# Kernel tuning notes

Measured on AMD Instinct MI355X. Metric: run time of the kernel, lower is better.

The kernel has to match this reference:

```python
"""One layer of a hybrid diffusion / flow-matching backbone over latent tokens.

Parallel head groups (Hymba-style): a single combined input projection feeds two
token mixers that read the same adaLN-modulated RMSNorm input:
  * group A: multi-head latent attention (low-rank compressed q and kv, decoupled
    rotary key carrying 2-D axial grid positions),
  * group B: bidirectional HGRN2 gated linear recurrence with state expansion
    (chunkwise form, one scan per direction with its own forget-gate parameters
    and lower bound, summed).
Their head-group outputs are concatenated into one output projection. A dense
SwiGLU FFN is the channel mixer. Context tokens are an un-noised prefix through
the same weights (modulated by c_ctx); they read only context, latent tokens
read context + latent.

Inputs:  x (BATCH, SEQ, D_MODEL), c (BATCH, D_MODEL), ctx (BATCH, CTX_LEN, D_MODEL),
         c_ctx (D_MODEL,), plus per-layer weights.
Output:  latent stream (BATCH, SEQ, D_MODEL).
"""
import jax, jax.numpy as jnp
from jax import lax
import numpy as np

D_MODEL = 1024
BATCH = 8
SEQ = 4096
DEPTH = 1

GRID_W = 64
CTX_LEN = 256
EPS = 1e-6
ROPE_THETA = 10000.0
V_HEAD_DIM = 128
QK_NOPE_DIM = 128
QK_ROPE_DIM = 64
Q_LORA_RANK = 256
KV_LORA_RANK = 256
MLA_HEADS = D_MODEL // (2 * V_HEAD_DIM)
MLA_WIDTH = MLA_HEADS * V_HEAD_DIM
QK_HEAD_DIM = QK_NOPE_DIM + QK_ROPE_DIM
Q_BLOCK = 128
HGRN_KEY_DIM = 128
HGRN_VAL_DIM = 128
HGRN_HEADS = D_MODEL // (2 * HGRN_VAL_DIM)
HGRN_WIDTH = HGRN_HEADS * HGRN_KEY_DIM
CHUNK = 64
MIX_WIDTH = MLA_WIDTH + HGRN_HEADS * HGRN_VAL_DIM
IN_SIZES = (Q_LORA_RANK, KV_LORA_RANK, QK_ROPE_DIM,
            HGRN_WIDTH, HGRN_WIDTH, HGRN_WIDTH, HGRN_WIDTH, HGRN_WIDTH)
IN_COLS = sum(IN_SIZES)
D_FF = -(-8 * D_MODEL // (3 * 256)) * 256


def rmsnorm(x, g):
    x32 = x.astype(jnp.float32)
    y = x32 * lax.rsqrt(jnp.mean(x32 * x32, axis=-1, keepdims=True) + EPS)
    return (y * g.astype(jnp.float32)).astype(x.dtype)


def modulate(h, shift, scale):
    return h * (1.0 + scale) + shift


def axial_rope_2d(n):
    """cos/sin (n, QK_ROPE_DIM//2): first half of the frequencies for the row axis, second for the column axis."""
    rows = n // GRID_W
    row = jnp.broadcast_to(jnp.arange(rows)[:, None], (rows, GRID_W)).reshape(n)
    col = jnp.broadcast_to(jnp.arange(GRID_W)[None, :], (rows, GRID_W)).reshape(n)
    axis_dim = QK_ROPE_DIM // 2
    inv = 1.0 / (ROPE_THETA ** (jnp.arange(0, axis_dim, 2, dtype=jnp.float32) / axis_dim))
    ang = jnp.concatenate([row.astype(jnp.float32)[:, None] * inv,
                           col.astype(jnp.float32)[:, None] * inv], axis=-1)
    return jnp.cos(ang), jnp.sin(ang)


def apply_rope(x, cos, sin):
    """x (..., n, [H,] QK_ROPE_DIM); rotate-half separately within the row half and the column half."""
    if x.ndim == 4:
        cos, sin = cos[:, None, :], sin[:, None, :]
    nf = QK_ROPE_DIM // 4
    x32 = x.astype(jnp.float32)
    outs = []
    for a in range(2):
        xa = x32[..., a * 2 * nf:(a + 1) * 2 * nf]
        c, s = cos[..., a * nf:(a + 1) * nf], sin[..., a * nf:(a + 1) * nf]
        x1, x2 = xa[..., :nf], xa[..., nf:]
        outs.append(jnp.concatenate([x1 * c - x2 * s, x2 * c + x1 * s], axis=-1))
    return jnp.concatenate(outs, axis=-1).astype(x.dtype)


def attend_blocks(q, k, v):
    """Bidirectional softmax attention, 128-query blocks. q (B,N,H,dq), k (B,M,H,dq), v (B,M,H,dv)."""
    B, N, H, dq = q.shape
    nb = N // Q_BLOCK
    scale = 1.0 / float(np.sqrt(dq))
    qb = jnp.moveaxis(q.reshape(B, nb, Q_BLOCK, H, dq), 1, 0)

    def one(qblk):
        s = jnp.einsum('bqhd,bkhd->bhqk', qblk, k).astype(jnp.float32) * scale
        p = jax.nn.softmax(s, axis=-1).astype(v.dtype)
        return jnp.einsum('bhqk,bkhd->bqhd', p, v)

    o = lax.map(one, qb)
    return jnp.moveaxis(o, 0, 1).reshape(B, N, H, v.shape[-1])


def gla_chunked(q, k, v, log_f, s0):
    """HGRN2 recurrence S_t = diag(f_t) S_{t-1} + k_t v_t^T, o_t = S_t^T q_t, chunkwise.
    q, k, log_f (B,T,H,dk); v (B,T,H,dv); s0 (B,H,dk,dv). Returns (final state, o)."""
    B, T, H, dk = q.shape
    dv = v.shape[-1]
    nc = T // CHUNK

    def to_chunks(t):
        return jnp.moveaxis(t.reshape(B, nc, CHUNK, H, t.shape[-1]), 1, 0)

    mask = jnp.tril(jnp.ones((CHUNK, CHUNK), dtype=bool))

    def step(S, inp):
        qc, kc, vc, gc = inp
        b = jnp.cumsum(gc, axis=1)
        b_ref = b[:, CHUNK // 2 - 1][:, None]
        b_last = b[:, -1]
        o_inter = jnp.einsum('bchk,bhkv->bchv', qc * jnp.exp(b), S)
        A = jnp.einsum('bthk,bshk->bhts', qc * jnp.exp(b - b_ref), kc * jnp.exp(b_ref - b))
        A = jnp.where(mask, A, 0.0)
        o_intra = jnp.einsum('bhts,bshv->bthv', A, vc)
        S_new = jnp.exp(b_last)[..., None] * S + jnp.einsum(
            'bshk,bshv->bhkv', kc * jnp.exp(b_last[:, None] - b), vc)
        return S_new, o_inter + o_intra

    s_fin, o = lax.scan(step, s0, (to_chunks(q), to_chunks(k), to_chunks(v), to_chunks(log_f)))
    return s_fin, jnp.moveaxis(o, 0, 1).reshape(B, T, H, dv)


def scan_direction(q, k, v, log_f, s0, reverse):
    if reverse:
        q, k, v, log_f = (jnp.flip(t, axis=1) for t in (q, k, v, log_f))
    s_fin, o = gla_chunked(q, k, v, log_f, s0)
    if reverse:
        o = jnp.flip(o, axis=1)
    return s_fin, o


def token_mixer(h_lat, h_ctx, cos, sin, layer, w_in, g_qn, w_uq, g_kvn, w_ukv,
                lb_fwd, lb_bwd, g_on, w_out, with_ctx_out):
    """Parallel head groups: MLA group + bidirectional HGRN2 group, one in / one out projection."""
    B, N, _ = h_lat.shape
    L = h_ctx.shape[1]
    offs = [int(v) for v in np.cumsum(IN_SIZES)[:-1]]
    cq_l, ckv_l, kpe_l, hq_l, hi_l, hg_l, ff_l, fb_l = jnp.split(h_lat @ w_in, offs, axis=-1)
    cq_c, ckv_c, kpe_c, hq_c, hi_c, hg_c, ff_c, fb_c = jnp.split(h_ctx @ w_in, offs, axis=-1)

    def mla_q(cq, n):
        q = (rmsnorm(cq, g_qn) @ w_uq).reshape(B, n, MLA_HEADS, QK_HEAD_DIM)
        return q[..., :QK_NOPE_DIM], q[..., QK_NOPE_DIM:]

    def mla_kv(ckv, n):
        kv = (rmsnorm(ckv, g_kvn) @ w_ukv).reshape(B, n, MLA_HEADS, QK_NOPE_DIM + V_HEAD_DIM)
        return kv[..., :QK_NOPE_DIM], kv[..., QK_NOPE_DIM:]

    def full_k(k_nope, k_pe, n):
        k_pe = jnp.broadcast_to(k_pe[:, :, None, :], (B, n, MLA_HEADS, QK_ROPE_DIM))
        return jnp.concatenate([k_nope, k_pe], axis=-1)

    qn_l, qr_l = mla_q(cq_l, N)
    q_lat = jnp.concatenate([qn_l, apply_rope(qr_l, cos, sin)], axis=-1)
    kn_l, v_l = mla_kv(ckv_l, N)
    k_lat = full_k(kn_l, apply_rope(kpe_l, cos, sin), N)
    kn_c, v_c = mla_kv(ckv_c, L)
    k_ctx = full_k(kn_c, kpe_c, L)
    K = jnp.concatenate([k_ctx, k_lat], axis=1)
    V = jnp.concatenate([v_c, v_l], axis=1)
    o_mla_lat = attend_blocks(q_lat, K, V).reshape(B, N, MLA_WIDTH)

    def heads(t, n):
        return t.astype(jnp.float32).reshape(B, n, HGRN_HEADS, HGRN_KEY_DIM)

    def gates(fraw, lb_tab, n):
        lb = jnp.cumsum(jax.nn.softmax(lb_tab.astype(jnp.float32), axis=0), axis=0)[layer]
        f = lb + (1.0 - lb) * jax.nn.sigmoid(fraw.astype(jnp.float32))
        return heads(1.0 - f, n), heads(jnp.log(f), n)

    s0 = jnp.zeros((B, HGRN_HEADS, HGRN_KEY_DIM, HGRN_VAL_DIM), jnp.float32)
    q_hl, v_hl = heads(hq_l, N), heads(hi_l, N)
    q_hc, v_hc = heads(hq_c, L), heads(hi_c, L)
    o_h_lat = 0.0
    o_h_ctx = 0.0
    for fr_l, fr_c, lb_tab, rev in ((ff_l, ff_c, lb_fwd, False), (fb_l, fb_c, lb_bwd, True)):
        k_c, lf_c = gates(fr_c, lb_tab, L)
        s_ctx, o_c = scan_direction(q_hc, k_c, v_hc, lf_c, s0, rev)
        k_l, lf_l = gates(fr_l, lb_tab, N)
        _, o_l = scan_direction(q_hl, k_l, v_hl, lf_l, s_ctx, rev)
        o_h_lat = o_h_lat + o_l
        o_h_ctx = o_h_ctx + o_c

    def hgrn_out(o, hg, n):
        o = rmsnorm(o, g_on).astype(hg.dtype).reshape(B, n, HGRN_HEADS * HGRN_VAL_DIM)
        return o * jax.nn.silu(hg)

    lat_out = jnp.concatenate([o_mla_lat, hgrn_out(o_h_lat, hg_l, N)], axis=-1) @ w_out
    if not with_ctx_out:
        return lat_out, None
    qn_c, qr_c = mla_q(cq_c, L)
    q_ctx = jnp.concatenate([qn_c, qr_c], axis=-1)
    o_mla_ctx = attend_blocks(q_ctx, k_ctx, v_c).reshape(B, L, MLA_WIDTH)
    ctx_out = jnp.concatenate([o_mla_ctx, hgrn_out(o_h_ctx, hg_c, L)], axis=-1) @ w_out
    return lat_out, ctx_out


def swiglu(h, w_gate, w_up, w_down):
    return (jax.nn.silu(h @ w_gate) * (h @ w_up)) @ w_down


def setup_inputs(seed: int = 0) -> dict:
    key = jax.random.key(seed)
    ks = jax.random.split(key, 24)

    def nrm(k, shape, scale):
        return jax.random.normal(k, shape, jnp.float32) * scale

    def gain(k, shape):
        return 1.0 + nrm(k, shape, 0.05)

    return {
        "x": nrm(ks[0], (BATCH, SEQ, D_MODEL), 1.0),
        "c": nrm(ks[1], (BATCH, D_MODEL), 1.0),
        "ctx": nrm(ks[2], (BATCH, CTX_LEN, D_MODEL), 1.0),
        "c_ctx": nrm(ks[3], (D_MODEL,), 1.0),
        "w_mod": nrm(ks[4], (DEPTH, D_MODEL, 6 * D_MODEL), 0.5 * D_MODEL ** -0.5),
        "b_mod": nrm(ks[5], (DEPTH, 6 * D_MODEL), 0.02),
        "g_norm_mix": gain(ks[6], (DEPTH, D_MODEL)),
        "g_norm_ffn": gain(ks[7], (DEPTH, D_MODEL)),
        "w_in": nrm(ks[8], (DEPTH, D_MODEL, IN_COLS), D_MODEL ** -0.5),
        "g_q_norm": gain(ks[9], (DEPTH, Q_LORA_RANK)),
        "w_uq": nrm(ks[10], (DEPTH, Q_LORA_RANK, MLA_HEADS * QK_HEAD_DIM), Q_LORA_RANK ** -0.5),
        "g_kv_norm": gain(ks[11], (DEPTH, KV_LORA_RANK)),
        "w_ukv": nrm(ks[12], (DEPTH, KV_LORA_RANK, MLA_HEADS * (QK_NOPE_DIM + V_HEAD_DIM)), KV_LORA_RANK ** -0.5),
        "lb_fwd": nrm(ks[13], (DEPTH + 1, HGRN_WIDTH), 0.1),
        "lb_bwd": nrm(ks[14], (DEPTH + 1, HGRN_WIDTH), 0.1),
        "g_hgrn_norm": gain(ks[15], (DEPTH, HGRN_VAL_DIM)),
        "w_out": nrm(ks[16], (DEPTH, MIX_WIDTH, D_MODEL), MIX_WIDTH ** -0.5),
        "w_gate": nrm(ks[17], (DEPTH, D_MODEL, D_FF), D_MODEL ** -0.5),
        "w_up": nrm(ks[18], (DEPTH, D_MODEL, D_FF), D_MODEL ** -0.5),
        "w_down": nrm(ks[19], (DEPTH, D_FF, D_MODEL), D_FF ** -0.5),
        "g_final": gain(ks[20], (D_MODEL,)),
    }


def reference(x, c, ctx, c_ctx, w_mod, b_mod, g_norm_mix, g_norm_ffn, w_in, g_q_norm, w_uq,
              g_kv_norm, w_ukv, lb_fwd, lb_bwd, g_hgrn_norm, w_out, w_gate, w_up, w_down, g_final):
    N = x.shape[1]
    cos, sin = axial_rope_2d(N)
    for layer in range(DEPTH):
        mod = jax.nn.silu(c) @ w_mod[layer] + b_mod[layer]
        sh1, sc1, gt1, sh2, sc2, gt2 = jnp.split(mod[:, None, :], 6, axis=-1)
        mod_c = jax.nn.silu(c_ctx) @ w_mod[layer] + b_mod[layer]
        csh1, csc1, cgt1, csh2, csc2, cgt2 = jnp.split(mod_c, 6, axis=-1)
        update_ctx = layer < DEPTH - 1

        h = modulate(rmsnorm(x, g_norm_mix[layer]), sh1, sc1)
        hc = modulate(rmsnorm(ctx, g_norm_mix[layer]), csh1, csc1)
        mix_lat, mix_ctx = token_mixer(h, hc, cos, sin, layer, w_in[layer], g_q_norm[layer],
                                       w_uq[layer], g_kv_norm[layer], w_ukv[layer],
                                       lb_fwd, lb_bwd, g_hgrn_norm[layer], w_out[layer], update_ctx)
        x = x + gt1 * mix_lat
        h2 = modulate(rmsnorm(x, g_norm_ffn[layer]), sh2, sc2)
        x = x + gt2 * swiglu(h2, w_gate[layer], w_up[layer], w_down[layer])
        if update_ctx:
            ctx = ctx + cgt1 * mix_ctx
            hc2 = modulate(rmsnorm(ctx, g_norm_ffn[layer]), csh2, csc2)
            ctx = ctx + cgt2 * swiglu(hc2, w_gate[layer], w_up[layer], w_down[layer])
    return rmsnorm(x, g_final)
```

## Files before the change

### kernel.hip

```cpp
#include <hip/hip_runtime.h>
#include <hip/hip_cooperative_groups.h>
#include <hip/hip_bf16.h>
#include <cstdio>
#include <cstdint>
namespace cg = cooperative_groups;
namespace pg8 {
#define PG8_LAS __attribute__((address_space(3)))
typedef unsigned short bf16_t;
typedef short bf16x8 __attribute__((ext_vector_type(8)));
typedef float f32x4 __attribute__((ext_vector_type(4)));
typedef unsigned u32x4 __attribute__((ext_vector_type(4)));
constexpr int BM = 256, BK = 64, HALF = 128, HTB = HALF * BK * 2  , STAGE_BYTES = 8 * HTB, NXCD = 8, WGM = 8;

__host__ __device__ __forceinline__ int lds_byte(int r, int c) { const int st = (r >> 4) * 2 + (c >> 5), rr = r & 15, cc = c & 31, ob = rr * 64 + cc * 2; return st * 1024 + (ob ^ (((ob >> 9) & 1) << 5)); }
__host__ __device__ __forceinline__ void stage_rc(int b, int& R, int& C) { const int st = b / 1024, sb = b % 1024, swz = sb ^ (((sb >> 9) & 1) << 5); R = (st >> 1) * 16 + swz / 64; C = (st & 1) * 32 + (swz % 64) / 2; }
__host__ __device__ __forceinline__ int perm32(int rho) { const int n = rho >> 4, i = rho & 15; return 8 * (i >> 2) + 4 * n + (i & 3); }

struct Unit { int pm, pn; };
struct Gemm { const bf16_t* A; const bf16_t* Bt; int M, N, K; };

struct StaticOrder {
    int nM, nN, nwg, G, c;
    __host__ __device__ void init(int M, int N, int G_, int c_) { nM = M / BM; nN = N / BM; nwg = nM * nN; G = G_; c = c_; }
    __host__ __device__ bool next(int i, Unit& u) const {
        const long L = (long)i * G + c; if (L >= nwg) return false;
        int wgid = (int)L; { const int q = nwg / NXCD, r = nwg % NXCD, xcd = wgid % NXCD, off = wgid / NXCD; wgid = (xcd < r ? xcd * (q + 1) : r * (q + 1) + (xcd - r) * q) + off; }
        const int nig = WGM * nN, gid = wgid / nig, fm = gid * WGM, gsz = (nM - fm) < WGM ? (nM - fm) : WGM;
        u.pm = fm + ((wgid % nig) % gsz); u.pn = (wgid % nig) / gsz; return true;
    }
    __device__ __forceinline__ void a_ready(const Unit&) const {}
    __device__ __forceinline__ void done(const Unit&) const {}
};

__device__ __forceinline__ unsigned cvt_pk_bf16(float lo, float hi) { unsigned r; asm volatile("v_cvt_pk_bf16_f32 %0, %1, %2" : "=v"(r) : "v"(lo), "v"(hi)); return r; }
typedef float f32x2 __attribute__((ext_vector_type(2)));
template <class Epi, class Sched, bool ALIGN_EPI = false, bool SP2 = false>
__device__ __forceinline__ void gemm_phase(PG8_LAS unsigned char* lds, const Gemm g, const Sched& S, const Epi& E) {
    const int tid = threadIdx.x, wid = __builtin_amdgcn_readfirstlane(tid >> 6), lane = tid & 63, wr = wid >> 2, wc = wid & 3, fr = lane & 15, fq = lane >> 4;
    const int K = g.K, nt = K / BK;
    unsigned voffA[2], voffB[2];
#pragma unroll
    for (int i = 0; i < 2; ++i) { int R, C; stage_rc(tid * 16 + i * 8192, R, C); const int Rb = Epi::PERM ? ((R & ~31) + perm32(R & 31)) : R;
        voffA[i] = (unsigned)(R * K + C) * 2u; voffB[i] = (unsigned)(Rb * K + C) * 2u; }
    const size_t kstep = (size_t)(BK * 2);
    const size_t hstep = (size_t)HALF * K * 2;
    const size_t tstep = 2 * hstep;
    const unsigned ldsw = (unsigned)wid * 1024u;
    const int aoff = lds_byte(wr * 64 + fr, fq * 8), boff = lds_byte(wc * 32 + fr, fq * 8);
#define PG8_SA(b, h) (((b) * 2 + (h)) * HTB)
#define PG8_SB(b, h) ((4 + (b) * 2 + (h)) * HTB)
#define PG8_STAGE(bufoff, gbase, voff) do { _Pragma("unroll") for (int _i = 0; _i < 2; ++_i) \
        __builtin_amdgcn_global_load_lds((const unsigned*)((const char*)(gbase) + (voff)[_i]), (PG8_LAS unsigned*)(lds + (bufoff) + ldsw + _i * 8192), 16, 0, 0); } while (0)
#define PG8_LDA(dst, b, h) do { _Pragma("unroll") for (int m = 0; m < 4; ++m) _Pragma("unroll") for (int k = 0; k < 2; ++k) dst[m][k] = *(const PG8_LAS bf16x8*)(lds + PG8_SA(b, h) + aoff + m * 2048 + k * 1024); } while (0)
#define PG8_LDB(dst, b, h) do { _Pragma("unroll") for (int n = 0; n < 2; ++n) _Pragma("unroll") for (int k = 0; k < 2; ++k) dst[n][k] = *(const PG8_LAS bf16x8*)(lds + PG8_SB(b, h) + boff + n * 2048 + k * 1024); } while (0)
#define PG8_MMA(ai, bj, At, Bt) do { __builtin_amdgcn_s_setprio(1); _Pragma("unroll") for (int m = 0; m < 4; ++m) _Pragma("unroll") for (int n = 0; n < 2; ++n) _Pragma("unroll") for (int k = 0; k < 2; ++k) \
        acc[ai][bj][m][n] = __builtin_amdgcn_mfma_f32_16x16x32_bf16(Bt[n][k], At[m][k], acc[ai][bj][m][n], 0, 0, 0); __builtin_amdgcn_s_setprio(0); } while (0)
#define PG8_WAIT_V(n) asm volatile("s_waitcnt vmcnt(" #n ")" ::: "memory")
#define PG8_WAIT_L(n) asm volatile("s_waitcnt lgkmcnt(" #n ")" ::: "memory")
#define PG8_BAR __builtin_amdgcn_s_barrier()
#define PG8_SCHED __builtin_amdgcn_sched_barrier(0)
    Unit cur, nxt; int ui = 0;
    if (!S.next(0, cur)) return;
    f32x4 acc[2][2][4][2];
#pragma unroll
    for (int a = 0; a < 2; ++a)
#pragma unroll
        for (int b = 0; b < 2; ++b)
#pragma unroll
            for (int m = 0; m < 4; ++m)
#pragma unroll
                for (int n = 0; n < 2; ++n) acc[a][b][m][n] = (f32x4){0.f, 0.f, 0.f, 0.f};
    bf16x8 At[4][2], B0[2][2], B1[2][2];
    const char* cA = (const char*)g.A + (size_t)cur.pm * tstep; const char* cB = (const char*)g.Bt + (size_t)cur.pn * tstep;
    S.a_ready(cur);
    if constexpr (SP2) {
        PG8_STAGE(PG8_SB(0, 0), cB, voffB); PG8_STAGE(PG8_SB(0, 1), cB + hstep, voffB); PG8_STAGE(PG8_SA(0, 0), cA, voffA); PG8_STAGE(PG8_SA(0, 1), cA + hstep, voffA);
        if (wr == 1) PG8_BAR;
        PG8_WAIT_V(2); PG8_BAR;
        PG8_STAGE(PG8_SB(1, 0), cB + kstep, voffB); PG8_STAGE(PG8_SA(1, 0), cA + kstep, voffA); PG8_STAGE(PG8_SB(1, 1), cB + hstep + kstep, voffB);
        PG8_WAIT_V(6); PG8_BAR;
    } else {
        PG8_STAGE(PG8_SB(0, 0), cB, voffB); PG8_STAGE(PG8_SA(0, 0), cA, voffA); PG8_STAGE(PG8_SB(0, 1), cB + hstep, voffB); PG8_STAGE(PG8_SA(0, 1), cA + hstep, voffA);
        if (wr == 1) PG8_BAR;
        PG8_WAIT_V(4); PG8_BAR;
        PG8_STAGE(PG8_SB(1, 0), cB + kstep, voffB); PG8_STAGE(PG8_SA(1, 0), cA + kstep, voffA); PG8_STAGE(PG8_SB(1, 1), cB + hstep + kstep, voffB);
        PG8_WAIT_V(6); PG8_BAR;
    }
    for (;;) {
        const bool has_next = S.next(ui + 1, nxt);
        const char* nA = has_next ? (const char*)g.A + (size_t)nxt.pm * tstep : cA; const char* nB = has_next ? (const char*)g.Bt + (size_t)nxt.pn * tstep : cB;
#pragma unroll 1
        for (int t = 0; t < nt; t += 2) {
            const bool last = (t == nt - 2);
            const char* a1 = cA + (size_t)(t + 1) * kstep;
            const char* a2 = last ? nA : cA + (size_t)(t + 2) * kstep; const char* b2 = last ? nB : cB + (size_t)(t + 2) * kstep;
            const char* a3 = a2 + kstep; const char* b3 = b2 + kstep;
            if (last && has_next) S.a_ready(nxt);
            if constexpr (SP2) {
            PG8_LDB(B0, 0, 0); PG8_LDB(B1, 0, 1); PG8_SCHED; PG8_LDA(At, 0, 0); PG8_STAGE(PG8_SA(1, 1), a1 + hstep, voffA);
            PG8_WAIT_V(8); PG8_WAIT_L(0); PG8_BAR; PG8_MMA(0, 0, At, B0); PG8_MMA(0, 1, At, B1); PG8_BAR; PG8_SCHED;
            PG8_LDA(At, 0, 1); PG8_STAGE(PG8_SB(0, 0), b2, voffB); PG8_STAGE(PG8_SB(0, 1), b2 + hstep, voffB); PG8_STAGE(PG8_SA(0, 0), a2, voffA);
            PG8_WAIT_V(8); PG8_WAIT_L(0); PG8_BAR; PG8_MMA(1, 0, At, B0); PG8_MMA(1, 1, At, B1); PG8_BAR; PG8_SCHED;
            PG8_LDB(B0, 1, 0); PG8_LDB(B1, 1, 1); PG8_SCHED; PG8_LDA(At, 1, 0); PG8_STAGE(PG8_SA(0, 1), a2 + hstep, voffA);
            PG8_WAIT_V(8); PG8_WAIT_L(0); PG8_BAR; PG8_MMA(0, 0, At, B0); PG8_MMA(0, 1, At, B1); PG8_BAR; PG8_SCHED;
            PG8_LDA(At, 1, 1); PG8_STAGE(PG8_SB(1, 0), b3, voffB); PG8_STAGE(PG8_SB(1, 1), b3 + hstep, voffB); PG8_STAGE(PG8_SA(1, 0), a3, voffA);
            PG8_WAIT_V(8); PG8_WAIT_L(0); PG8_BAR; PG8_MMA(1, 0, At, B0); PG8_MMA(1, 1, At, B1); PG8_BAR; PG8_SCHED;
            } else {
            PG8_LDB(B0, 0, 0); PG8_SCHED; PG8_LDA(At, 0, 0); PG8_STAGE(PG8_SA(1, 1), a1 + hstep, voffA);
            PG8_WAIT_L(8); PG8_BAR; PG8_WAIT_L(0); PG8_MMA(0, 0, At, B0); PG8_BAR; PG8_SCHED;
            PG8_LDB(B1, 0, 1); PG8_STAGE(PG8_SB(0, 0), b2, voffB);
            PG8_BAR; PG8_WAIT_L(0); PG8_MMA(0, 1, At, B1); PG8_BAR;
            PG8_LDA(At, 0, 1); PG8_STAGE(PG8_SA(0, 0), a2, voffA);
            PG8_BAR; PG8_WAIT_L(0); PG8_MMA(1, 0, At, B0); PG8_BAR; PG8_SCHED;
            PG8_STAGE(PG8_SB(0, 1), b2 + hstep, voffB);
            PG8_WAIT_V(6); PG8_BAR; PG8_MMA(1, 1, At, B1); PG8_BAR;
            PG8_LDB(B0, 1, 0); PG8_SCHED; PG8_LDA(At, 1, 0); PG8_STAGE(PG8_SA(0, 1), a2 + hstep, voffA);
            PG8_WAIT_L(8); PG8_BAR; PG8_WAIT_L(0); PG8_MMA(0, 0, At, B0); PG8_BAR; PG8_SCHED;
            PG8_LDB(B1, 1, 1); PG8_STAGE(PG8_SB(1, 0), b3, voffB);
            PG8_BAR; PG8_WAIT_L(0); PG8_MMA(0, 1, At, B1); PG8_BAR;
            PG8_LDA(At, 1, 1); PG8_STAGE(PG8_SA(1, 0), a3, voffA);
            PG8_BAR; PG8_WAIT_L(0); PG8_MMA(1, 0, At, B0); PG8_BAR; PG8_SCHED;
            PG8_STAGE(PG8_SB(1, 1), b3 + hstep, voffB);
            PG8_WAIT_V(6); PG8_BAR; PG8_MMA(1, 1, At, B1); PG8_BAR;
            }
        }
        if constexpr (ALIGN_EPI) { if (wr == 0) PG8_BAR; }
        if constexpr (!Epi::AFTER_DRAIN) { E(acc, cur, wr, wc, fr, fq); S.done(cur); }
        if (!has_next) break;
#pragma unroll
        for (int a = 0; a < 2; ++a)
#pragma unroll
            for (int b = 0; b < 2; ++b)
#pragma unroll
                for (int m = 0; m < 4; ++m)
#pragma unroll
                    for (int n = 0; n < 2; ++n) acc[a][b][m][n] = (f32x4){0.f, 0.f, 0.f, 0.f};
        cur = nxt; cA = nA; cB = nB; ++ui;
        if constexpr (ALIGN_EPI) { if (wr == 1) PG8_BAR; }
    }
    PG8_WAIT_V(0);
    if constexpr (!ALIGN_EPI) { if (wr == 0) PG8_BAR; }
    PG8_BAR;
    if constexpr (Epi::AFTER_DRAIN) { E.fused(acc, cur, wr, wc, fr, fq, lds, wid, lane); S.done(cur); }
#undef PG8_SA
#undef PG8_SB
#undef PG8_STAGE
#undef PG8_LDA
#undef PG8_LDB
#undef PG8_MMA
#undef PG8_WAIT_V
#undef PG8_WAIT_L
#undef PG8_BAR
#undef PG8_SCHED
}
}

#define LAS __attribute__((address_space(3)))
typedef unsigned short bf16_t;
typedef short bf16x8 __attribute__((ext_vector_type(8)));
typedef short s16x4 __attribute__((ext_vector_type(4)));
typedef float f32x4 __attribute__((ext_vector_type(4)));
typedef float f32x16 __attribute__((ext_vector_type(16)));
typedef unsigned u32x4 __attribute__((ext_vector_type(4)));
typedef unsigned u32x2 __attribute__((ext_vector_type(2)));

constexpr int NB = 8, SEQ = 4096, DM = 1024, CTXL = 256;
constexpr int ML = NB * SEQ, MC = NB * CTXL, MT = ML + MC;
constexpr int NIN = 3136, NINP = 3328, DFF = 2816, KVL = CTXL + SEQ;
constexpr int NCH = 68;
constexpr float EPS = 1e-6f;
constexpr size_t MiB = 1u << 20;
constexpr size_t WS_MOD = 0, WS_LBF = 256 * 1024, WS_LBB = 258 * 1024, WS_RCOS = 260 * 1024, WS_RSIN = 264 * 1024, WS_ROWSS = 512 * 1024;
constexpr size_t WS_WIN = 1 * MiB, WS_WUQ = 8 * MiB, WS_WUKV = 8 * MiB + 512 * 1024, WS_WOUT = 9 * MiB, WS_WGU = 11 * MiB, WS_WDN = 22 * MiB, WS_DG = 28 * MiB;
constexpr size_t WS_A = 32 * MiB;
constexpr size_t WS_CQ = 169 * MiB, WS_CKV = 186 * MiB, WS_HQ = 203 * MiB, WS_HI = 237 * MiB, WS_HG = 271 * MiB, WS_GF = 305 * MiB, WS_GB = 339 * MiB;
constexpr size_t WS_V = 373 * MiB, WS_MIX = 407 * MiB, WS_ACT = 169 * MiB, WS_RSSP = 471 * MiB, WS_BAR = 480 * MiB, WS_END = 481 * MiB;
constexpr int LDS_BYTES = 147456;

__device__ __forceinline__ unsigned f2bf(float f) { unsigned u = __builtin_bit_cast(unsigned, f); return (u + 0x7fffu + ((u >> 16) & 1u)) >> 16; }
__device__ __forceinline__ float bf2f(unsigned h) { return __builtin_bit_cast(float, h << 16); }
typedef __bf16 bf16v2_t __attribute__((ext_vector_type(2)));
__device__ __forceinline__ unsigned pk2(float lo, float hi) { bf16v2_t v; v.x = (__bf16)lo; v.y = (__bf16)hi; return __builtin_bit_cast(unsigned, v); }
__device__ __forceinline__ float wave_sum(float v) {
#pragma unroll
    for (int o = 1; o < 64; o <<= 1) v += __shfl_xor(v, o);
    return v;
}
__device__ __forceinline__ float sigmoidf_(float x) { return 1.f / (1.f + __expf(-x)); }
#define LDS_WAIT() asm volatile("s_waitcnt lgkmcnt(0)" ::: "memory")

struct Args {
    const float *x, *c, *ctx, *c_ctx, *w_mod, *b_mod, *g_mix, *g_ffn, *w_in, *g_qn, *w_uq, *g_kvn, *w_ukv, *lb_fwd, *lb_bwd, *g_on, *w_out, *w_gate, *w_up, *w_down, *g_final;
    float* out; unsigned char* ws; int ph_lo, ph_hi;
};

__device__ __forceinline__ void p0_mod_item(const Args& a, char* ldsc, int item) {
    float* sl = (float*)ldsc;
    float* red = sl + 9216;
    const int tid = threadIdx.x, wave = tid >> 6, lane = tid & 63;
    for (int i = tid; i < 9216; i += 512) { const float v = (i < 8192) ? a.c[i] : a.c_ctx[i - 8192]; sl[i] = v * sigmoidf_(v); }
    __syncthreads();
    float acc[9];
#pragma unroll
    for (int r = 0; r < 9; ++r) acc[r] = 0.f;
    const float* wp = a.w_mod + (size_t)(wave * 128) * 6144 + item * 64 + lane;
#pragma unroll 4
    for (int k = 0; k < 128; ++k) {
        const float w = wp[(size_t)k * 6144];
#pragma unroll
        for (int r = 0; r < 9; ++r) acc[r] += sl[r * 1024 + wave * 128 + k] * w;
    }
#pragma unroll
    for (int r = 0; r < 9; ++r) red[(wave * 9 + r) * 64 + lane] = acc[r];
    __syncthreads();
    float* MOD = (float*)(a.ws + WS_MOD);
    for (int i = tid; i < 576; i += 512) {
        const int r = i >> 6, l = i & 63; float s = 0.f;
#pragma unroll
        for (int w = 0; w < 8; ++w) s += red[(w * 9 + r) * 64 + l];
        MOD[r * 6144 + item * 64 + l] = s + a.b_mod[item * 64 + l];
    }
    __syncthreads();
}
__device__ __forceinline__ void p0_transpose_item(const float* W, int N, bf16_t* WT, int Kd, int drow0, const float* kscale, float* scr, int k0, int n0, int lane) {
#pragma unroll 8
    for (int i = 0; i < 32; ++i) { const int kk = 2 * i + (lane >> 5); float v = W[(size_t)(k0 + kk) * N + n0 + (lane & 31)]; if (kscale) v *= kscale[k0 + kk]; scr[kk * 33 + (lane & 31)] = v; }
    LDS_WAIT(); asm volatile("" ::: "memory");
    const int c = lane & 7;
#pragma unroll
    for (int j = 0; j < 4; ++j) { const int n = (lane >> 3) + 8 * j; const float* s = scr + (8 * c) * 33 + n;
        u32x4 o; o.x = pk2(s[0 * 33], s[1 * 33]); o.y = pk2(s[2 * 33], s[3 * 33]); o.z = pk2(s[4 * 33], s[5 * 33]); o.w = pk2(s[6 * 33], s[7 * 33]);
        *(u32x4*)(WT + (size_t)(drow0 + n) * Kd + k0 + 8 * c) = o; }
    LDS_WAIT(); asm volatile("" ::: "memory");
}
__device__ __forceinline__ void p0_prologue(const Args& a, char* ldsc, int G) {
    const int tid = threadIdx.x, wave = tid >> 6, lane = tid & 63;
    unsigned char* ws = a.ws;
    if (blockIdx.x < 96) p0_mod_item(a, ldsc, blockIdx.x);
    if ((int)blockIdx.x == G - 1) {
        float* LBF = (float*)(ws + WS_LBF); float* LBB = (float*)(ws + WS_LBB);
        LBF[tid] = 1.f / (1.f + __expf(a.lb_fwd[512 + tid] - a.lb_fwd[tid]));
        LBB[tid] = 1.f / (1.f + __expf(a.lb_bwd[512 + tid] - a.lb_bwd[tid]));
        float* RC = (float*)(ws + WS_RCOS); float* RS = (float*)(ws + WS_RSIN);
        for (int i = tid; i < 1024; i += 512) {
            const int pos = i >> 4, fi = i & 15;
            const float inv = exp2f(-(float)fi * (13.287712379549449f / 16.f));
            const float ang = (float)pos * inv;
            const float kq = rintf(ang * 0.15915494309189535f);
            float r = fmaf(-kq, 6.28125f, ang); r = fmaf(-kq, 0.0019353071795864769f, r);
            RC[i] = __cosf(r); RS[i] = __sinf(r);
        }
    }
    { u32x4* pz = (u32x4*)(ws + WS_WIN + (size_t)NIN * 1024 * 2); const u32x4 z = {0u, 0u, 0u, 0u};
      for (int i = blockIdx.x * 512 + tid; i < (NINP - NIN) * 1024 * 2 / 16; i += G * 512) pz[i] = z; }
    float* scr = (float*)(ldsc + wave * 16384);
    const int gw = blockIdx.x * 8 + wave, NGW = G * 8;
    constexpr int I_IN = 16 * 98, I_UQ = 4 * 24, I_UKV = 4 * 32, I_OUT = 16 * 32, I_G = 16 * 88, I_DN = 44 * 32;
    constexpr int NITEMS = I_IN + I_UQ + I_UKV + I_OUT + 2 * I_G + I_DN;
    for (int it = gw; it < NITEMS; it += NGW) {
        int r = it;
        if (r < I_IN) { const int kb = r / 98, nb = r % 98; p0_transpose_item(a.w_in, NIN, (bf16_t*)(ws + WS_WIN), 1024, 32 * nb, nullptr, scr, 64 * kb, 32 * nb, lane); continue; } r -= I_IN;
        if (r < I_UQ) { const int kb = r / 24, nb = r % 24; p0_transpose_item(a.w_uq, 768, (bf16_t*)(ws + WS_WUQ), 256, 32 * nb, a.g_qn, scr, 64 * kb, 32 * nb, lane); continue; } r -= I_UQ;
        if (r < I_UKV) { const int kb = r / 32, nb = r % 32; p0_transpose_item(a.w_ukv, 1024, (bf16_t*)(ws + WS_WUKV), 256, 32 * nb, a.g_kvn, scr, 64 * kb, 32 * nb, lane); continue; } r -= I_UKV;
        if (r < I_OUT) { const int kb = r / 32, nb = r % 32; p0_transpose_item(a.w_out, 1024, (bf16_t*)(ws + WS_WOUT), 1024, 32 * nb, nullptr, scr, 64 * kb, 32 * nb, lane); continue; } r -= I_OUT;
        if (r < 2 * I_G) { const int up = r >= I_G; if (up) r -= I_G; const int kb = r / 88, nb = r % 88, n0 = 32 * nb;
            const int drow = (n0 >> 7) * 256 + (n0 & 127) + (up ? 128 : 0);
            p0_transpose_item(up ? a.w_up : a.w_gate, DFF, (bf16_t*)(ws + WS_WGU), 1024, drow, nullptr, scr, 64 * kb, n0, lane); continue; } r -= 2 * I_G;
        { const int kb = r / 32, nb = r % 32; p0_transpose_item(a.w_down, 1024, (bf16_t*)(ws + WS_WDN), DFF, 32 * nb, nullptr, scr, 64 * kb, 32 * nb, lane); }
    }
}

__device__ __forceinline__ void row_norm_mod_bf16(const float* src, const float* g, const float* sh, const float* sc, bf16_t* dst, int lane) {
    const f32x4* xr = (const f32x4*)src + lane;
    f32x4 v[4]; float s = 0.f;
#pragma unroll
    for (int j = 0; j < 4; ++j) { v[j] = xr[64 * j]; s += (v[j].x * v[j].x + v[j].y * v[j].y) + (v[j].z * v[j].z + v[j].w * v[j].w); }
    const float rstd = rsqrtf(wave_sum(s) * (1.f / 1024.f) + EPS);
    u32x2* o8 = (u32x2*)dst + lane;
#pragma unroll
    for (int j = 0; j < 4; ++j) {
        const f32x4 gg = ((const f32x4*)g)[lane + 64 * j], s1 = ((const f32x4*)sc)[lane + 64 * j], s0 = ((const f32x4*)sh)[lane + 64 * j];
        const f32x4 y = v[j] * rstd * gg * (s1 + 1.f) + s0;
        u32x2 w; w.x = pk2(y.x, y.y); w.y = pk2(y.z, y.w); o8[64 * j] = w;
    }
}
__device__ __forceinline__ void row_norm_f32(float* row, const float* g, int lane) {
    f32x4* xr = (f32x4*)row + lane;
    f32x4 v[4]; float s = 0.f;
#pragma unroll
    for (int j = 0; j < 4; ++j) { v[j] = xr[64 * j]; s += (v[j].x * v[j].x + v[j].y * v[j].y) + (v[j].z * v[j].z + v[j].w * v[j].w); }
    const float rstd = rsqrtf(wave_sum(s) * (1.f / 1024.f) + EPS);
#pragma unroll
    for (int j = 0; j < 4; ++j) { f32x4 o = v[j] * rstd * ((const f32x4*)g)[lane + 64 * j];
#ifdef SANITIZE
        o.x = __builtin_isfinite(o.x) ? o.x : 1000.f; o.y = __builtin_isfinite(o.y) ? o.y : 1000.f; o.z = __builtin_isfinite(o.z) ? o.z : 1000.f; o.w = __builtin_isfinite(o.w) ? o.w : 1000.f;
#endif
        xr[64 * j] = o; }
}

__device__ __forceinline__ void rope8(float (&v)[8], int fq, const float* rc, const float* rs, int pos, bool apply) {
    const int ib = pos * 16 + 8 * (fq & 1);
#pragma unroll
    for (int e = 0; e < 8; ++e) {
        const float partner = __shfl_xor(v[e], 32);
        const float cs = rc[ib + e], sn = rs[ib + e];
        const float r = (fq < 2) ? (v[e] * cs - partner * sn) : (v[e] * cs + partner * sn);
        v[e] = apply ? r : v[e];
    }
}
__device__ __forceinline__ u32x4 pack8(const float (&v)[8]) { u32x4 w; w.x = pk2(v[0], v[1]); w.y = pk2(v[2], v[3]); w.z = pk2(v[4], v[5]); w.w = pk2(v[6], v[7]); return w; }

struct EpiInProj {
    static constexpr bool PERM = true, AFTER_DRAIN = false;
    unsigned char* ws; bf16_t* Kb;
    __device__ __forceinline__ void operator()(const pg8::f32x4 (&acc)[2][2][4][2], const pg8::Unit& u, int wr, int wc, int fr, int fq) const {
        float* RSS = (float*)(ws + WS_RSSP); const float* RC = (const float*)(ws + WS_RCOS); const float* RS = (const float*)(ws + WS_RSIN);
#pragma unroll
        for (int bj = 0; bj < 2; ++bj) {
            const int cbase = u.pn * 256 + bj * 128 + wc * 32;
            if (cbase >= NIN) continue;
            const int c0 = cbase + 8 * fq;
#pragma unroll
            for (int ai = 0; ai < 2; ++ai)
#pragma unroll
                for (int m = 0; m < 4; ++m) {
                    const int row = u.pm * 256 + ai * 128 + wr * 64 + m * 16 + fr;
                    float v[8];
#pragma unroll
                    for (int e = 0; e < 4; ++e) { v[e] = acc[ai][bj][m][0][e]; v[4 + e] = acc[ai][bj][m][1][e]; }
                    if (cbase < 512) {
                        bf16_t* dst = (bf16_t*)(ws + WS_CQ + (cbase < 256 ? (size_t)0 : (WS_CKV - WS_CQ))) + (size_t)row * 256 + (c0 & 255);
                        *(u32x4*)dst = pack8(v);
                        float ss = 0.f;
#pragma unroll
                        for (int e = 0; e < 8; ++e) ss += v[e] * v[e];
                        ss += __shfl_xor(ss, 16); ss += __shfl_xor(ss, 32);
                        if (fq == 0) RSS[((size_t)row * 2 + (cbase < 256 ? 0 : 1)) * 8 + bj * 4 + wc] = ss;
                    } else if (cbase < 576) {
                        const int axis = (cbase - 512) >> 5;
                        const bool lat = row < ML;
                        const int n = row & 4095;
                        const int pos = axis ? (n & 63) : (n >> 6);
                        rope8(v, fq, RC, RS, lat ? pos : 0, lat);
                        const int b = lat ? (row >> 12) : ((row - ML) >> 8);
                        const int kvpos = lat ? (CTXL + n) : ((row - ML) & 255);
                        const u32x4 w = pack8(v);
#pragma unroll
                        for (int h = 0; h < 4; ++h) *(u32x4*)(Kb + ((size_t)(b * 4 + h) * KVL + kvpos) * 192 + 128 + axis * 32 + 8 * fq) = w;
                    } else if (cbase < 2112) {
                        const int seg = (cbase - 576) >> 9;
                        bf16_t* base = (bf16_t*)(ws + WS_HQ + (size_t)seg * (WS_HI - WS_HQ));
                        *(u32x4*)(base + (size_t)row * 512 + (c0 - 576 - seg * 512)) = pack8(v);
                    } else {
                        const int dirn = (cbase - 2112) >> 9, j = c0 - 2112 - dirn * 512;
                        const float* lbp = (const float*)(ws + WS_LBF + (size_t)dirn * (WS_LBB - WS_LBF)) + j;
                        typedef _Float16 h8 __attribute__((ext_vector_type(8)));
                        h8 o;
#pragma unroll
                        for (int e = 0; e < 8; ++e) { const float lb = lbp[e]; const float f = lb + (1.f - lb) * sigmoidf_(v[e]); o[e] = (_Float16)__logf(f); }
                        *(h8*)((_Float16*)(ws + WS_GF + (size_t)dirn * (WS_GB - WS_GF)) + (size_t)row * 512 + j) = o;
                    }
                }
        }
    }
};
struct EpiQ {
    static constexpr bool PERM = true, AFTER_DRAIN = false;
    bf16_t* Q; const float* RSS; const float *RC, *RS;
    __device__ __forceinline__ void operator()(const pg8::f32x4 (&acc)[2][2][4][2], const pg8::Unit& u, int wr, int wc, int fr, int fq) const {
#pragma unroll
        for (int bj = 0; bj < 2; ++bj) {
            const int cbase = u.pn * 256 + bj * 128 + wc * 32;
            const int h = cbase / 192, d0 = cbase - h * 192;
            const bool rope = d0 >= 128; const int axis = (d0 - 128) >> 5;
#pragma unroll
            for (int ai = 0; ai < 2; ++ai)
#pragma unroll
                for (int m = 0; m < 4; ++m) {
                    const int row = u.pm * 256 + ai * 128 + wr * 64 + m * 16 + fr;
                    const f32x4 s0 = *(const f32x4*)(RSS + (size_t)row * 16), s1 = *(const f32x4*)(RSS + (size_t)row * 16 + 4);
                    const float rstd = rsqrtf((((s0.x + s0.y) + (s0.z + s0.w)) + ((s1.x + s1.y) + (s1.z + s1.w))) * (1.f / 256.f) + EPS);
                    float v[8];
#pragma unroll
                    for (int e = 0; e < 4; ++e) { v[e] = acc[ai][bj][m][0][e] * rstd; v[4 + e] = acc[ai][bj][m][1][e] * rstd; }
                    const int b = row >> 12, n = row & 4095;
                    if (rope) { const int pos = axis ? (n & 63) : (n >> 6); rope8(v, fq, RC, RS, pos, true); }
                    *(u32x4*)(Q + ((size_t)(b * 4 + h) * SEQ + n) * 192 + d0 + 8 * fq) = pack8(v);
                    asm volatile("" ::: "memory");
                }
        }
    }
};
struct EpiKV {
    static constexpr bool PERM = true, AFTER_DRAIN = false;
    bf16_t *Kb, *Vb; const float* RSS;
    __device__ __forceinline__ void operator()(const pg8::f32x4 (&acc)[2][2][4][2], const pg8::Unit& u, int wr, int wc, int fr, int fq) const {
#pragma unroll
        for (int bj = 0; bj < 2; ++bj) {
            const int cbase = u.pn * 256 + bj * 128 + wc * 32;
            const int h = cbase >> 8, j0 = cbase & 255;
#pragma unroll
            for (int ai = 0; ai < 2; ++ai)
#pragma unroll
                for (int m = 0; m < 4; ++m) {
                    const int row = u.pm * 256 + ai * 128 + wr * 64 + m * 16 + fr;
                    const f32x4 s0 = *(const f32x4*)(RSS + (size_t)row * 16 + 8), s1 = *(const f32x4*)(RSS + (size_t)row * 16 + 12);
                    const float rstd = rsqrtf((((s0.x + s0.y) + (s0.z + s0.w)) + ((s1.x + s1.y) + (s1.z + s1.w))) * (1.f / 256.f) + EPS);
                    float v[8];
#pragma unroll
                    for (int e = 0; e < 4; ++e) { v[e] = acc[ai][bj][m][0][e] * rstd; v[4 + e] = acc[ai][bj][m][1][e] * rstd; }
                    const bool lat = row < ML;
                    const int b = lat ? (row >> 12) : ((row - ML) >> 8);
                    const int kvpos = lat ? (CTXL + (row & 4095)) : ((row - ML) & 255);
                    const size_t r = (size_t)(b * 4 + h) * KVL + kvpos;
                    if (j0 < 128) *(u32x4*)(Kb + r * 192 + j0 + 8 * fq) = pack8(v);
                    else          *(u32x4*)(Vb + r * 128 + (j0 - 128) + 8 * fq) = pack8(v);
                    asm volatile("" ::: "memory");
                }
        }
    }
};
struct EpiRes {
    static constexpr bool PERM = false, AFTER_DRAIN = false;
    const float* base; float* out; const float* gate;
    __device__ __forceinline__ void operator()(const pg8::f32x4 (&acc)[2][2][4][2], const pg8::Unit& u, int wr, int wc, int fr, int fq) const {
#pragma unroll
        for (int ai = 0; ai < 2; ++ai)
#pragma unroll
            for (int m = 0; m < 4; ++m) {
                const int row = u.pm * 256 + ai * 128 + wr * 64 + m * 16 + fr;
                const float* gp = gate + (size_t)(row >> 12) * 6144;
#pragma unroll
                for (int bj = 0; bj < 2; ++bj)
#pragma unroll
                    for (int n = 0; n < 2; ++n) {
                        const int c = u.pn * 256 + bj * 128 + wc * 32 + 16 * n + 4 * fq;
                        const f32x4 g = *(const f32x4*)(gp + c), bs = *(const f32x4*)(base + (size_t)row * 1024 + c);
                        const pg8::f32x4 a4 = acc[ai][bj][m][n];
                        f32x4 o; o.x = bs.x + g.x * a4[0]; o.y = bs.y + g.y * a4[1]; o.z = bs.z + g.z * a4[2]; o.w = bs.w + g.w * a4[3];
                        *(f32x4*)(out + (size_t)row * 1024 + c) = o;
                    }
            }
    }
};
struct EpiSwiglu {
    static constexpr bool PERM = true, AFTER_DRAIN = false;
    bf16_t* ACT;
    __device__ __forceinline__ void operator()(const pg8::f32x4 (&acc)[2][2][4][2], const pg8::Unit& u, int wr, int wc, int fr, int fq) const {
#pragma unroll
        for (int ai = 0; ai < 2; ++ai)
#pragma unroll
            for (int m = 0; m < 4; ++m) {
                const int row = u.pm * 256 + ai * 128 + wr * 64 + m * 16 + fr;
                float v[8];
#pragma unroll
                for (int n = 0; n < 2; ++n)
#pragma unroll
                    for (int e = 0; e < 4; ++e) { const float g = acc[ai][0][m][n][e], uu = acc[ai][1][m][n][e]; v[4 * n + e] = g * sigmoidf_(g) * uu; }
                *(u32x4*)(ACT + (size_t)row * DFF + u.pn * 128 + wc * 32 + 8 * fq) = pack8(v);
            }
    }
};

#ifndef ATT_QREG
#define ATT_QREG 2
#endif
namespace att {
constexpr int NW = 8, QBLK = 32, KVBLK = 64;
constexpr float SCALE = 0.07216878364870322f;
constexpr float THR = 8.f;
constexpr int LDQ = 192, LDK = 192, LDV = 128, LDO = 1024;
constexpr int SHM_V = KVBLK * 128 * 2, SHM_K = KVBLK * 192 * 2, SHM_ATTN = 2 * SHM_V + 2 * SHM_K;
static_assert(SHM_ATTN <= 163840, "attention LDS");
#define KSWZ(row, colB) ((row) * 384 + ((colB) ^ (((row) & 7) << 4)))
#define SBAR() __builtin_amdgcn_sched_barrier(0)
__device__ __forceinline__ int crow(int r, int hi) { return (r & 3) + 8 * (r >> 2) + 4 * hi; }
__device__ __forceinline__ unsigned cvtpk(float lo, float hi) { return pk2(lo, hi); }
__device__ __forceinline__ void partialSM(f32x16& p0, f32x16& p1, float& m_reg, float& mn, float& alpha) {
  constexpr float C = SCALE * 1.4426950408889634f;
  float pmax = p0[0];
#pragma unroll
  for (int r = 1; r < 16; ++r) pmax = fmaxf(pmax, p0[r]);
#pragma unroll
  for (int r = 0; r < 16; ++r) pmax = fmaxf(pmax, p1[r]);
  { auto rr = __builtin_amdgcn_permlane32_swap(__float_as_uint(pmax), __float_as_uint(pmax), false, false);
    pmax = fmaxf(__uint_as_float(rr[0]), __uint_as_float(rr[1])); }
  if (__builtin_expect(__all(pmax - m_reg <= THR / SCALE), 1)) { mn = m_reg; alpha = 1.f; }
  else { mn = fmaxf(m_reg, pmax); alpha = __builtin_amdgcn_exp2f((m_reg - mn) * C); m_reg = mn; }
  float mnC = -mn * C;
#pragma unroll
  for (int r = 0; r < 16; ++r) p0[r] = fmaf(p0[r], C, mnC);
#pragma unroll
  for (int r = 0; r < 16; ++r) p1[r] = fmaf(p1[r], C, mnC);
#pragma unroll
  for (int r = 0; r < 16; ++r) p0[r] = __builtin_amdgcn_exp2f(p0[r]);
}
__device__ __forceinline__ void finishSM(f32x16& p0, f32x16& p1, float alpha, float& l_reg, bf16x8& pa0, bf16x8& pa1, bf16x8& pa2, bf16x8& pa3) {
#pragma unroll
  for (int r = 0; r < 16; ++r) p1[r] = __builtin_amdgcn_exp2f(p1[r]);
  float ps = 0;
#pragma unroll
  for (int r = 0; r < 16; ++r) ps += p0[r];
#pragma unroll
  for (int r = 0; r < 16; ++r) ps += p1[r];
  { auto rr = __builtin_amdgcn_permlane32_swap(__float_as_uint(ps), __float_as_uint(ps), false, false);
    ps = __uint_as_float(rr[0]) + __uint_as_float(rr[1]); }
  l_reg = l_reg * alpha + ps;
#define PK4(P, BASE, OUT) do { unsigned a0 = cvtpk(P[BASE + 0], P[BASE + 1]), a1 = cvtpk(P[BASE + 2], P[BASE + 3]);   \
    unsigned b0 = cvtpk(P[BASE + 4], P[BASE + 5]), b1 = cvtpk(P[BASE + 6], P[BASE + 7]);                              \
    auto r0 = __builtin_amdgcn_permlane32_swap(a0, b0, false, false); auto r1 = __builtin_amdgcn_permlane32_swap(a1, b1, false, false); \
    u32x4 w = {r0[0], r1[0], r0[1], r1[1]}; OUT = *reinterpret_cast<bf16x8*>(&w); } while (0)
  PK4(p0, 0, pa0); PK4(p0, 8, pa1); PK4(p1, 0, pa2); PK4(p1, 8, pa3);
#undef PK4
}
__device__ __forceinline__ void qkt(f32x16& p0, f32x16& p1, const char* Ks, const bf16x8* qr, int r32, int hi) {
  p0 = f32x16{}; p1 = f32x16{};
#pragma unroll
  for (int d0 = 0; d0 < 12; ++d0) { int cb = (d0 * 16 + hi * 8) * 2;
    bf16x8 b0 = *reinterpret_cast<const bf16x8*>(Ks + KSWZ(r32, cb));
    bf16x8 b1 = *reinterpret_cast<const bf16x8*>(Ks + KSWZ(32 + r32, cb));
    p0 = __builtin_amdgcn_mfma_f32_32x32x16_bf16(b0, qr[d0], p0, 0, 0, 0);
    p1 = __builtin_amdgcn_mfma_f32_32x32x16_bf16(b1, qr[d0], p1, 0, 0, 0); }
}
__device__ __forceinline__ int v_st(int k, int c) { const int kk = (k & ~0xC) | ((k & 4) << 1) | ((k & 8) >> 1); return ((kk >> 3) * 4 + (c >> 5)) * 512 + ((kk & 7) * 32 + (c & 31)) * 2; }
__device__ __forceinline__ int v_rd_base(int lane) { return ((lane & 3) << 3) | (((lane >> 2) & 3) << 6) | (((lane >> 4) & 1) << 5) | (((lane >> 5) & 1) << 8); }
constexpr int v_rd_off(int d0, int ks, int half) { return d0 * 512 + ks * 4096 + half * 2048; }
template <int OFF> __device__ __forceinline__ s16x4 tr_read(int vb) {
  s16x4 r; asm volatile("ds_read_b64_tr_b16 %0, %1 offset:%2" : "=&v"(r) : "v"(vb), "i"(OFF) : "memory"); return r;
}
template <int D0> __device__ __forceinline__ void pv_one(f32x16& od, int vb, bf16x8 pa0, bf16x8 pa1, bf16x8 pa2, bf16x8 pa3) {
  const s16x4 l0 = tr_read<v_rd_off(D0, 0, 0)>(vb), h0 = tr_read<v_rd_off(D0, 0, 1)>(vb), l1 = tr_read<v_rd_off(D0, 1, 0)>(vb), h1 = tr_read<v_rd_off(D0, 1, 1)>(vb);
  const s16x4 l2 = tr_read<v_rd_off(D0, 2, 0)>(vb), h2 = tr_read<v_rd_off(D0, 2, 1)>(vb), l3 = tr_read<v_rd_off(D0, 3, 0)>(vb), h3 = tr_read<v_rd_off(D0, 3, 1)>(vb);
  asm volatile("s_waitcnt lgkmcnt(0)" ::: "memory"); SBAR();
#define PK(L, H) (bf16x8){L[0], L[1], L[2], L[3], H[0], H[1], H[2], H[3]}
  od = __builtin_amdgcn_mfma_f32_32x32x16_bf16(pa0, PK(l0, h0), od, 0, 0, 0);
  od = __builtin_amdgcn_mfma_f32_32x32x16_bf16(pa1, PK(l1, h1), od, 0, 0, 0);
  od = __builtin_amdgcn_mfma_f32_32x32x16_bf16(pa2, PK(l2, h2), od, 0, 0, 0);
  od = __builtin_amdgcn_mfma_f32_32x32x16_bf16(pa3, PK(l3, h3), od, 0, 0, 0);
#undef PK
}
__device__ __forceinline__ void pv_d0(f32x16* o, int vb, bf16x8 pa0, bf16x8 pa1, bf16x8 pa2, bf16x8 pa3) {
  pv_one<0>(o[0], vb, pa0, pa1, pa2, pa3); pv_one<1>(o[1], vb, pa0, pa1, pa2, pa3); pv_one<2>(o[2], vb, pa0, pa1, pa2, pa3); pv_one<3>(o[3], vb, pa0, pa1, pa2, pa3);
}
__device__ __forceinline__ void attn_body(const bf16_t* __restrict__ Qb, const bf16_t* __restrict__ Kh, const bf16_t* __restrict__ Vh, bf16_t* __restrict__ Ob, int seq, char* lds) {
  const int tid = threadIdx.x, wid = tid >> 6, lane = tid & 63, r32 = lane & 31, hi = lane >> 5;
  char* V_lds = lds; char* K_lds = lds + 2 * SHM_V;
  float m_reg = -1e30f, l_reg = 0; f32x16 o[4] = {}; bf16x8 qr[12];
  const bf16_t* Qw = Qb + (long)(wid * QBLK + r32) * LDQ + hi * 8;
#pragma unroll
  for (int d0 = 0; d0 < 12; ++d0) qr[d0] = *reinterpret_cast<const bf16x8*>(Qw + d0 * 16);
  const int sr = tid >> 4, sc = (tid & 15) * 8, vst0 = v_st(sr, sc), vst1 = v_st(32 + sr, sc);
  const int kid0 = tid, kid1 = tid + 512, kid2 = tid + 1024;
  const int kr0 = kid0 / 24, kc0 = kid0 % 24, kr1 = kid1 / 24, kc1 = kid1 % 24, kr2 = kid2 / 24, kc2 = kid2 % 24;
  const int kg0 = kr0 * LDK + kc0 * 8, kg1 = kr1 * LDK + kc1 * 8, kg2 = kr2 * LDK + kc2 * 8;
  const int kl0 = KSWZ(kr0, kc0 * 16), kl1 = KSWZ(kr1, kc1 * 16), kl2 = KSWZ(kr2, kc2 * 16);
  const int vb0 = (int)(uintptr_t)V_lds + v_rd_base(lane);
  bf16x8 sA_v0, sA_v1, sA_k0, sA_k1, sA_k2;
#define SLOADA(k0) do { sA_v0 = *(const bf16x8*)&Vh[(long)((k0) + sr) * LDV + sc]; sA_v1 = *(const bf16x8*)&Vh[(long)((k0) + 32 + sr) * LDV + sc]; \
    sA_k0 = *(const bf16x8*)&Kh[(long)(k0) * LDK + kg0]; sA_k1 = *(const bf16x8*)&Kh[(long)(k0) * LDK + kg1]; sA_k2 = *(const bf16x8*)&Kh[(long)(k0) * LDK + kg2]; } while (0)
#define SWRITEA(b) do { *(bf16x8*)(V_lds + (b) * SHM_V + vst0) = sA_v0; *(bf16x8*)(V_lds + (b) * SHM_V + vst1) = sA_v1; \
    *(bf16x8*)(K_lds + (b) * SHM_K + kl0) = sA_k0; *(bf16x8*)(K_lds + (b) * SHM_K + kl1) = sA_k1; *(bf16x8*)(K_lds + (b) * SHM_K + kl2) = sA_k2; } while (0)
#define SWAIT() asm volatile("s_waitcnt vmcnt(0)" ::: "memory")
#define RESC(a) do { if (__any((a) < 1.f)) { \
    _Pragma("unroll") for (int r = 0; r < 16; ++r) { const float al_ = __shfl((a), crow(r, hi)); _Pragma("unroll") for (int d = 0; d < 4; ++d) o[d][r] *= al_; } } } while (0)
  const int NT = seq / KVBLK;
  SLOADA(0); SWAIT(); SWRITEA(0); __syncthreads();
#pragma unroll 1
  for (int j = 0; j < NT; ++j) {
    const int b = j & 1;
    if (j + 1 < NT) SLOADA((j + 1) * KVBLK);
    f32x16 p0, p1; float mn, al; bf16x8 pa0, pa1, pa2, pa3;
    SBAR(); qkt(p0, p1, K_lds + b * SHM_K, qr, r32, hi);
    partialSM(p0, p1, m_reg, mn, al);
    RESC(al);
    finishSM(p0, p1, al, l_reg, pa0, pa1, pa2, pa3); SBAR();
    pv_d0(o, vb0 + b * SHM_V, pa0, pa1, pa2, pa3);
    if (j + 1 < NT) { SWAIT(); SWRITEA(b ^ 1); }
    __syncthreads();
  }
  float rli[16];
#pragma unroll
  for (int r = 0; r < 16; ++r) rli[r] = __builtin_amdgcn_rcpf(__shfl(l_reg, crow(r, hi)));
  bf16_t* Ow = Ob + (long)(wid * QBLK) * LDO;
#pragma unroll
  for (int r = 0; r < 16; ++r) { int orow = crow(r, hi);
#pragma unroll
    for (int d0 = 0; d0 < 4; ++d0) Ow[(long)orow * LDO + d0 * 32 + r32] = (bf16_t)f2bf(o[d0][r] * rli[r]); }
  asm volatile("s_waitcnt vmcnt(0)" ::: "memory");
  __syncthreads();
#undef SLOADA
#undef SWRITEA
#undef SWAIT
#undef RESC
}
}

__device__ __forceinline__ int hgrn_chunk_row0(int dir, int b, int p) {
    if (p < 4) return ML + b * CTXL + 64 * (dir ? 3 - p : p);
    return b * SEQ + 64 * (dir ? 63 - (p - 4) : p - 4);
}
__device__ __forceinline__ void hgrn_cumsum(const _Float16* G, int k, int qd, int dir, float* qt, float (&gv)[16], float (&bl)[16], float& tot, float& bref) {
#pragma unroll
    for (int i = 0; i < 16; ++i) gv[i] = (float)G[(size_t)(16 * qd + i) * 512 + k];
    float run = 0.f;
    if (dir == 0) {
#pragma unroll
        for (int i = 0; i < 16; ++i) { run += gv[i]; bl[i] = run; }
    } else {
#pragma unroll
        for (int i = 15; i >= 0; --i) { run += gv[i]; bl[i] = run; }
    }
    qt[qd * 128 + k] = run;
    __syncthreads();
    const float q0 = qt[k], q1 = qt[128 + k], q2 = qt[256 + k], q3 = qt[384 + k];
    tot = (q0 + q1) + (q2 + q3);
    float off;
    if (dir == 0) { off = (qd > 0 ? q0 : 0.f) + (qd > 1 ? q1 : 0.f) + (qd > 2 ? q2 : 0.f); bref = q0 + q1; }
    else          { off = (qd < 3 ? q3 : 0.f) + (qd < 2 ? q2 : 0.f) + (qd < 1 ? q1 : 0.f); bref = q2 + q3; }
#pragma unroll
    for (int i = 0; i < 16; ++i) bl[i] += off;
}
__device__ __forceinline__ void hgrn_passA(const Args& a, char* lds, int item) {
    const int tid = threadIdx.x, wave = tid >> 6, lane = tid & 63, r32 = lane & 31, hi = lane >> 5;
    const int dir = item / (32 * NCH), rem = item % (32 * NCH), bh = rem / NCH, p = rem % NCH, b = bh >> 2, h = bh & 3;
#ifdef EXPR_SKIPCTX
    if (p < 4) return;
#endif
#ifdef EXPR_ONLYCTX
    if (p >= 4) return;
#endif
    const int row0 = hgrn_chunk_row0(dir, b, p);
    const _Float16* G = (const _Float16*)(a.ws + (dir ? WS_GB : WS_GF)) + (size_t)row0 * 512 + h * 128;
    const bf16_t* Vp = (const bf16_t*)(a.ws + WS_HI) + (size_t)row0 * 512 + h * 128;
    char* Kt = lds; char* Vt = lds + 128 * 144; float* qt = (float*)(lds + 2 * 128 * 144);
    const int k = tid & 127, qd = tid >> 7;
    float gv[16], bl[16], tot, bref;
    hgrn_cumsum(G, k, qd, dir, qt, gv, bl, tot, bref);
    unsigned kw[8], vw[8];
#pragma unroll
    for (int i = 0; i < 8; ++i) {
        const float k0 = (1.f - __expf(gv[2 * i])) * __expf(tot - bl[2 * i]), k1 = (1.f - __expf(gv[2 * i + 1])) * __expf(tot - bl[2 * i + 1]);
        kw[i] = pk2(k0, k1);
        vw[i] = (unsigned)Vp[(size_t)(16 * qd + 2 * i) * 512 + k] | ((unsigned)Vp[(size_t)(16 * qd + 2 * i + 1) * 512 + k] << 16);
    }
    *(u32x4*)(Kt + k * 144 + qd * 32) = (u32x4){kw[0], kw[1], kw[2], kw[3]}; *(u32x4*)(Kt + k * 144 + qd * 32 + 16) = (u32x4){kw[4], kw[5], kw[6], kw[7]};
    *(u32x4*)(Vt + k * 144 + qd * 32) = (u32x4){vw[0], vw[1], vw[2], vw[3]}; *(u32x4*)(Vt + k * 144 + qd * 32 + 16) = (u32x4){vw[4], vw[5], vw[6], vw[7]};
    const size_t slot = (size_t)(dir * 32 + bh) * NCH + p;
    if (qd == 0) ((float*)(a.ws + WS_DG))[slot * 128 + k] = __expf(tot);
    __syncthreads();
    const int kb = wave >> 1, vb0 = (wave & 1) * 2;
    f32x16 acc0 = {}, acc1 = {};
#pragma unroll
    for (int ks = 0; ks < 4; ++ks) {
        const bf16x8 af = *(const bf16x8*)(Kt + (32 * kb + r32) * 144 + ks * 32 + hi * 16);
        const bf16x8 b0 = *(const bf16x8*)(Vt + (32 * vb0 + r32) * 144 + ks * 32 + hi * 16);
        const bf16x8 b1 = *(const bf16x8*)(Vt + (32 * (vb0 + 1) + r32) * 144 + ks * 32 + hi * 16);
        acc0 = __builtin_amdgcn_mfma_f32_32x32x16_bf16(af, b0, acc0, 0, 0, 0);
        acc1 = __builtin_amdgcn_mfma_f32_32x32x16_bf16(af, b1, acc1, 0, 0, 0);
    }
    bf16_t* Lt = (bf16_t*)(a.ws + WS_A) + slot * 16384;
#pragma unroll
    for (int rg = 0; rg < 4; ++rg) {
        const int k4 = 32 * kb + 8 * rg + 4 * hi;
        u32x2 w0, w1; w0.x = pk2(acc0[4 * rg], acc0[4 * rg + 1]); w0.y = pk2(acc0[4 * rg + 2], acc0[4 * rg + 3]);
        w1.x = pk2(acc1[4 * rg], acc1[4 * rg + 1]); w1.y = pk2(acc1[4 * rg + 2], acc1[4 * rg + 3]);
#ifdef EXPT1
        w0.x = 0x3f803f80u; w0.y = 0x3f803f80u; w1.x = 0x3f803f80u; w1.y = 0x3f803f80u;
#endif
        *(u32x2*)(Lt + (size_t)(32 * vb0 + r32) * 128 + k4) = w0;
        *(u32x2*)(Lt + (size_t)(32 * (vb0 + 1) + r32) * 128 + k4) = w1;
    }
    __syncthreads();
}
__device__ __forceinline__ void hgrn_passB(const Args& a, int G) {
    bf16_t* LS = (bf16_t*)(a.ws + WS_A); const float* DG = (const float*)(a.ws + WS_DG);
    for (int it = blockIdx.x * 512 + threadIdx.x; it < 64 * 2048; it += G * 512) {
        const int dbh = it >> 11, e8 = it & 2047, k0 = (e8 & 15) * 8;
        bf16_t* base = LS + (size_t)dbh * NCH * 16384 + e8 * 8; const float* dp = DG + (size_t)dbh * NCH * 128 + k0;
        float S[8];
#pragma unroll
        for (int e = 0; e < 8; ++e) S[e] = 0.f;
#pragma unroll 4
        for (int p = 0; p < NCH; ++p) {
            const u32x4 L = *(const u32x4*)(base + (size_t)p * 16384);
            const f32x4 d0 = *(const f32x4*)(dp + p * 128), d1 = *(const f32x4*)(dp + p * 128 + 4);
            if (p >= 4) { u32x4 w; w.x = pk2(S[0], S[1]); w.y = pk2(S[2], S[3]); w.z = pk2(S[4], S[5]); w.w = pk2(S[6], S[7]); *(u32x4*)(base + (size_t)p * 16384) = w; }
            S[0] = d0.x * S[0] + bf2f(L.x & 0xffffu); S[1] = d0.y * S[1] + bf2f(L.x >> 16);
            S[2] = d0.z * S[2] + bf2f(L.y & 0xffffu); S[3] = d0.w * S[3] + bf2f(L.y >> 16);
            S[4] = d1.x * S[4] + bf2f(L.z & 0xffffu); S[5] = d1.y * S[5] + bf2f(L.z >> 16);
            S[6] = d1.z * S[6] + bf2f(L.w & 0xffffu); S[7] = d1.w * S[7] + bf2f(L.w >> 16);
        }
    }
}
__device__ __forceinline__ void hgrn_passC(const Args& a, char* lds, int item) {
    const int tid = threadIdx.x, wave = tid >> 6, lane = tid & 63, r32 = lane & 31, hi = lane >> 5;
    const int bh = item >> 6, lc = item & 63, b = bh >> 2, h = bh & 3;
    const int row0 = b * SEQ + 64 * lc;
    char* St = lds; char* Qd = lds + 34816; char* Qd2 = lds + 52224; char* Kd2 = lds + 69632; char* Vt = lds + 87040; char* Bs = lds + 105472;
    float* qt = (float*)(lds + 138240); float* brefs = (float*)(lds + 140288);
    const int k = tid & 127, qd = tid >> 7;
    {
        const bf16_t* Vp = (const bf16_t*)(a.ws + WS_HI) + (size_t)row0 * 512 + h * 128;
        unsigned vw[8];
#pragma unroll
        for (int i = 0; i < 8; ++i) vw[i] = (unsigned)Vp[(size_t)(16 * qd + 2 * i) * 512 + k] | ((unsigned)Vp[(size_t)(16 * qd + 2 * i + 1) * 512 + k] << 16);
        *(u32x4*)(Vt + k * 144 + qd * 32) = (u32x4){vw[0], vw[1], vw[2], vw[3]}; *(u32x4*)(Vt + k * 144 + qd * 32 + 16) = (u32x4){vw[4], vw[5], vw[6], vw[7]};
    }
    const int rb = wave >> 2, cb = wave & 3;
    f32x16 o = {};
#pragma unroll 1
    for (int dir = 0; dir < 2; ++dir) {
        const int p = dir ? 4 + 63 - lc : 4 + lc;
        const size_t slot = (size_t)(dir * 32 + bh) * NCH + p;
        {
            const u32x4* Sg = (const u32x4*)((const bf16_t*)(a.ws + WS_A) + slot * 16384);
#pragma unroll
            for (int i = 0; i < 4; ++i) { const int id = tid + 512 * i; *(u32x4*)(St + (id >> 4) * 272 + (id & 15) * 16) = Sg[id]; }
        }
        const _Float16* G = (const _Float16*)(a.ws + (dir ? WS_GB : WS_GF)) + (size_t)row0 * 512 + h * 128;
        {
            float gv[16], bl[16], tot, bref;
            hgrn_cumsum(G, k, qd, dir, qt, gv, bl, tot, bref);
#pragma unroll
            for (int i = 0; i < 16; ++i) ((float*)Bs)[(16 * qd + i) * 128 + k] = bl[i];
            if (qd == 0) brefs[k] = bref;
        }
        __syncthreads();
        {
            const int tok = tid >> 3, ks = (tid & 7) * 16;
            typedef _Float16 h8 __attribute__((ext_vector_type(8)));
            const h8 g0 = *(const h8*)(G + (size_t)tok * 512 + ks), g1 = *(const h8*)(G + (size_t)tok * 512 + ks + 8);
            const bf16_t* Qp = (const bf16_t*)(a.ws + WS_HQ) + (size_t)(row0 + tok) * 512 + h * 128 + ks;
            const u32x4 q0 = *(const u32x4*)Qp, q1 = *(const u32x4*)(Qp + 8);
            float qd_[16], qd2_[16], kd2_[16];
#pragma unroll
            for (int e = 0; e < 16; ++e) {
                const float g = e < 8 ? (float)g0[e & 7] : (float)g1[e & 7];
                const unsigned qw = e < 8 ? q0[(e & 7) >> 1] : q1[(e & 7) >> 1];
                const float q = bf2f((e & 1) ? (qw >> 16) : (qw & 0xffffu));
                const float bb = ((const float*)Bs)[tok * 128 + ks + e], d = bb - brefs[ks + e];
                qd_[e] = q * __expf(bb); qd2_[e] = q * __expf(d); kd2_[e] = (1.f - __expf(g)) * __expf(-d);
            }
#pragma unroll
            for (int hlf = 0; hlf < 2; ++hlf) {
                u32x4 w;
                w.x = pk2(qd_[8 * hlf + 0], qd_[8 * hlf + 1]); w.y = pk2(qd_[8 * hlf + 2], qd_[8 * hlf + 3]); w.z = pk2(qd_[8 * hlf + 4], qd_[8 * hlf + 5]); w.w = pk2(qd_[8 * hlf + 6], qd_[8 * hlf + 7]);
                *(u32x4*)(Qd + tok * 272 + ks * 2 + hlf * 16) = w;
                w.x = pk2(qd2_[8 * hlf + 0], qd2_[8 * hlf + 1]); w.y = pk2(qd2_[8 * hlf + 2], qd2_[8 * hlf + 3]); w.z = pk2(qd2_[8 * hlf + 4], qd2_[8 * hlf + 5]); w.w = pk2(qd2_[8 * hlf + 6], qd2_[8 * hlf + 7]);
                *(u32x4*)(Qd2 + tok * 272 + ks * 2 + hlf * 16) = w;
                w.x = pk2(kd2_[8 * hlf + 0], kd2_[8 * hlf + 1]); w.y = pk2(kd2_[8 * hlf + 2], kd2_[8 * hlf + 3]); w.z = pk2(kd2_[8 * hlf + 4], kd2_[8 * hlf + 5]); w.w = pk2(kd2_[8 * hlf + 6], kd2_[8 * hlf + 7]);
                *(u32x4*)(Kd2 + tok * 272 + ks * 2 + hlf * 16) = w;
            }
        }
        __syncthreads();
        const int tr = (wave & 3) >> 1, tc = wave & 1;
        f32x16 pacc = {};
#pragma unroll
        for (int kk = 0; kk < 8; ++kk) {
            const bf16x8 af = *(const bf16x8*)(Qd + (32 * rb + r32) * 272 + kk * 32 + hi * 16);
            const bf16x8 bf = *(const bf16x8*)(St + (32 * cb + r32) * 272 + kk * 32 + hi * 16);
            o = __builtin_amdgcn_mfma_f32_32x32x16_bf16(af, bf, o, 0, 0, 0);
            const bf16x8 a2 = *(const bf16x8*)(Qd2 + (32 * tr + r32) * 272 + kk * 32 + hi * 16);
            const bf16x8 b2 = *(const bf16x8*)(Kd2 + (32 * tc + r32) * 272 + kk * 32 + hi * 16);
            pacc = __builtin_amdgcn_mfma_f32_32x32x16_bf16(a2, b2, pacc, 0, 0, 0);
        }
        if (wave < 4) {
#pragma unroll
            for (int r = 0; r < 16; ++r) {
                const int t = 32 * tr + att::crow(r, hi), s = 32 * tc + r32;
                const bool keep = dir ? (s >= t) : (s <= t);
                *(bf16_t*)(Bs + t * 144 + s * 2) = (bf16_t)f2bf(keep ? pacc[r] : 0.f);
            }
        }
        __syncthreads();
#pragma unroll
        for (int ks = 0; ks < 4; ++ks) {
            const bf16x8 af = *(const bf16x8*)(Bs + (32 * rb + r32) * 144 + ks * 32 + hi * 16);
            const bf16x8 bf = *(const bf16x8*)(Vt + (32 * cb + r32) * 144 + ks * 32 + hi * 16);
            o = __builtin_amdgcn_mfma_f32_32x32x16_bf16(af, bf, o, 0, 0, 0);
        }
        __syncthreads();
    }
#pragma unroll
    for (int r = 0; r < 16; ++r) ((float*)Bs)[(32 * rb + att::crow(r, hi)) * 128 + 32 * cb + r32] = o[r];
    __syncthreads();
    {
        const int tok = tid >> 3, vs = (tid & 7) * 16;
        float ov[16]; float ss = 0.f;
#pragma unroll
        for (int e = 0; e < 16; ++e) { ov[e] = ((const float*)Bs)[tok * 128 + vs + e]; ss += ov[e] * ov[e]; }
        ss += __shfl_xor(ss, 1); ss += __shfl_xor(ss, 2); ss += __shfl_xor(ss, 4);
        const float rstd = rsqrtf(ss * (1.f / 128.f) + EPS);
        const bf16_t* Hg = (const bf16_t*)(a.ws + WS_HG) + (size_t)(row0 + tok) * 512 + h * 128 + vs;
        const u32x4 h0 = *(const u32x4*)Hg, h1 = *(const u32x4*)(Hg + 8);
        float res[16];
#pragma unroll
        for (int e = 0; e < 16; ++e) {
            const unsigned hw = e < 8 ? h0[(e & 7) >> 1] : h1[(e & 7) >> 1];
            const float hg = bf2f((e & 1) ? (hw >> 16) : (hw & 0xffffu));
            res[e] = ov[e] * rstd * a.g_on[vs + e] * (hg * sigmoidf_(hg));
        }
        bf16_t* Mx = (bf16_t*)(a.ws + WS_MIX) + (size_t)(row0 + tok) * 1024 + 512 + h * 128 + vs;
        u32x4 w;
        w.x = pk2(res[0], res[1]); w.y = pk2(res[2], res[3]); w.z = pk2(res[4], res[5]); w.w = pk2(res[6], res[7]); *(u32x4*)Mx = w;
        w.x = pk2(res[8], res[9]); w.y = pk2(res[10], res[11]); w.z = pk2(res[12], res[13]); w.w = pk2(res[14], res[15]); *(u32x4*)(Mx + 8) = w;
    }
    __syncthreads();
}

#define XB_TMO      128
#define XB_XCNT(j)  (256  + 64 * (j))
#define XB_XSUB(j)  (1280 + 64 * (j))
#define XB_XGEN(j)  (2304 + 64 * (j))
#define XB_TOP      3328
#define XB_TOPGEN   3392
#define XCD_BAR_WORDS 3456
#define XB_SPIN_CAP (1u << 18)

__device__ __forceinline__ unsigned xb_ld(unsigned* p)              { return __hip_atomic_load(p, __ATOMIC_RELAXED, __HIP_MEMORY_SCOPE_AGENT); }
__device__ __forceinline__ unsigned xb_add(unsigned* p, unsigned v) { return __hip_atomic_fetch_add(p, v, __ATOMIC_RELAXED, __HIP_MEMORY_SCOPE_AGENT); }
__device__ __forceinline__ unsigned xb_xcc_id() { return (unsigned)__builtin_amdgcn_s_getreg((3 << 11) | 20) & 0xFu; }
#define XB_SPIN(cond, bar) do { unsigned _sp = 0; while (cond) { __builtin_amdgcn_s_sleep(1); \
    if ((++_sp & 255u) == 0u) { if (xb_ld(&(bar)[XB_TMO])) break; if (_sp > XB_SPIN_CAP) { atomicAdd(&(bar)[XB_TMO], 1u); break; } } } } while (0)

struct XcdBarrier {
    unsigned* bar; unsigned x;
    volatile LAS unsigned* st;
};

__device__ __forceinline__ XcdBarrier xcd_barrier_post(unsigned* bar, volatile LAS unsigned* st) {
    XcdBarrier b; b.bar = bar; b.x = xb_xcc_id(); b.st = st;
    if (threadIdx.x == 0) (void)xb_add(&bar[XB_XCNT(b.x)], 1u);
    return b;
}
__device__ __forceinline__ void xcd_barrier_complete(unsigned* bar, unsigned x, unsigned& nloc, unsigned& nx) {
    const unsigned G = gridDim.x * gridDim.y * gridDim.z;
    unsigned sum, cnt, mine, sp = 0u;
    for (;;) {
        sum = 0u; cnt = 0u; mine = 0u;
#pragma unroll
        for (unsigned j = 0; j < 16; ++j) { const unsigned c = xb_ld(&bar[XB_XCNT(j)]); sum += c; cnt += (c > 0u) ? 1u : 0u; mine = (j == x) ? c : mine; }
        if (sum == G) break;
        __builtin_amdgcn_s_sleep(1);
        if ((++sp & 255u) == 0u) { if (xb_ld(&bar[XB_TMO])) break; if (sp > XB_SPIN_CAP) { atomicAdd(&bar[XB_TMO], 1u); break; } }
    }
    nloc = mine > 0u ? mine : 1u; nx = cnt > 0u ? cnt : 1u;
}

__device__ __forceinline__ void xcd_barrier(const XcdBarrier& b) {
    asm volatile("s_waitcnt vmcnt(0)" ::: "memory");
    __syncthreads();
    if (threadIdx.x == 0) {
        unsigned* bar = b.bar;
        __builtin_amdgcn_s_waitcnt(0);
        unsigned nloc = b.st[0], nx = b.st[1];
        if (nloc == 0u) { xcd_barrier_complete(bar, b.x, nloc, nx); b.st[0] = nloc; b.st[1] = nx; }
        const unsigned old = xb_add(&bar[XB_XSUB(b.x)], 1u);
        const unsigned gen = old / nloc;
        if (old + 1u == (gen + 1u) * nloc) {
            __builtin_amdgcn_fence(__ATOMIC_RELEASE, "agent");
            asm volatile("s_waitcnt vmcnt(0)" ::: "memory");
            const unsigned og = xb_add(&bar[XB_TOP], 1u);
            const unsigned tg = og / nx;
            if (og + 1u == (tg + 1u) * nx) xb_add(&bar[XB_TOPGEN], 1u);
            else XB_SPIN(xb_ld(&bar[XB_TOPGEN]) == tg, bar);
            __builtin_amdgcn_fence(__ATOMIC_ACQUIRE, "agent");
            xb_add(&bar[XB_XGEN(b.x)], 1u);
            asm volatile("s_waitcnt vmcnt(0)" ::: "memory");
        } else {
            XB_SPIN(xb_ld(&bar[XB_XGEN(b.x)]) == gen, bar);
            __builtin_amdgcn_fence(__ATOMIC_ACQUIRE, "agent");
            asm volatile("s_waitcnt vmcnt(0)" ::: "memory");
        }
    }
    __syncthreads();
}

__global__ void __launch_bounds__(512, 2) fwd_megakernel(Args a) {
    extern __shared__ __attribute__((aligned(16))) unsigned char lds[];
    cg::grid_group grid = cg::this_grid();
    const int tid = threadIdx.x, wave = __builtin_amdgcn_readfirstlane(tid >> 6), lane = tid & 63;
    const int G = gridDim.x;
    unsigned char* ws = a.ws;
    LAS unsigned char* ldsl = (LAS unsigned char*)lds;
    char* ldsc = (char*)lds;
    const int lo = a.ph_lo, hi = a.ph_hi;
#ifndef SKIPMASK
#define SKIPMASK 0
#endif
#ifndef REPMASK
#define REPMASK 0
#endif
#define REPN(k) (((REPMASK >> (k)) & 1) ? 2 : 1)
#define IN(k) (!((SKIPMASK >> (k)) & 1) && lo <= (k) && (k) < hi)
#define SEAM(k) do { if (lo <= (k) && (k) + 1 < hi) { if ((k) == 0) grid.sync(); else xcd_barrier(xbar); } } while (0)
    volatile LAS unsigned* xst = (volatile LAS unsigned*)(ldsl + LDS_BYTES - 16);
    if (tid < 4) xst[tid] = 0u;
    __syncthreads();
    XcdBarrier xbar; xbar.bar = (unsigned*)(ws + WS_BAR); xbar.x = 0; xbar.st = xst;
    if (hi - lo > 1) xbar = xcd_barrier_post((unsigned*)(ws + WS_BAR), xst);
    float* MOD = (float*)(ws + WS_MOD);
    float* RSS = (float*)(ws + WS_RSSP);
    const float* RC = (const float*)(ws + WS_RCOS); const float* RS = (const float*)(ws + WS_RSIN);
    bf16_t* Hb = (bf16_t*)(ws + WS_A);
    bf16_t* Qb = (bf16_t*)a.out;
    bf16_t* Kb = (bf16_t*)((char*)a.out + 48 * MiB);
    bf16_t* Vb = (bf16_t*)(ws + WS_V);
    bf16_t* MIX = (bf16_t*)(ws + WS_MIX);
    const int gw = blockIdx.x * 8 + wave, NGW = G * 8;

    if (IN(0)) { p0_prologue(a, ldsc, G); }
    SEAM(0);
    if (IN(1)) {
        for (int r = gw; r < MT; r += NGW) {
            const bool lat = r < ML; const float* src = lat ? a.x + (size_t)r * 1024 : a.ctx + (size_t)(r - ML) * 1024;
            const float* md = MOD + (size_t)(lat ? (r >> 12) : 8) * 6144;
            row_norm_mod_bf16(src, a.g_mix, md, md + 1024, Hb + (size_t)r * 1024, lane);
        }
    }
#ifdef ZERO_MIX
    if (IN(1)) { u32x4* mz = (u32x4*)(ws + WS_MIX); const u32x4 z = {0u, 0u, 0u, 0u}; for (size_t i = (size_t)blockIdx.x * 512 + tid; i < (size_t)ML * 1024 * 2 / 16; i += (size_t)G * 512) mz[i] = z; }
#endif
    SEAM(1);
    if (IN(2)) {
        pg8::Gemm g{Hb, (const bf16_t*)(ws + WS_WIN), MT, NINP, 1024}; pg8::StaticOrder S; S.init(MT, NINP, G, (int)blockIdx.x);
        EpiInProj E{ws, Kb};
        pg8::gemm_phase<EpiInProj, pg8::StaticOrder, true, true>(ldsl, g, S, E);
    }
    SEAM(2);
    if (IN(3)) {
#ifndef SKIP3A
        { pg8::Gemm g{(const bf16_t*)(ws + WS_CQ), (const bf16_t*)(ws + WS_WUQ), ML, 768, 256}; pg8::StaticOrder S; S.init(ML, 768, G, (int)blockIdx.x);
          EpiQ E{Qb, RSS, RC, RS};
          pg8::gemm_phase<EpiQ, pg8::StaticOrder, true, true>(ldsl, g, S, E); }
#endif
#ifndef SKIP3B
        { pg8::Gemm g{(const bf16_t*)(ws + WS_CKV), (const bf16_t*)(ws + WS_WUKV), MT, 1024, 256}; pg8::StaticOrder S; S.init(MT, 1024, G, (int)blockIdx.x);
          EpiKV E{Kb, Vb, RSS};
          pg8::gemm_phase<EpiKV, pg8::StaticOrder, true, true>(ldsl, g, S, E); }
#endif
#ifndef SKIP3C
        for (int it = blockIdx.x; it < 2 * 32 * NCH; it += G) hgrn_passA(a, ldsc, it);
#endif
    }
#ifdef EXPJ
    if (IN(3)) {
        const u32x4* srcA = (const u32x4*)(ws + EXPJ_A); const u32x4* srcB = (const u32x4*)(ws + EXPJ_B); u32x4* dst = (u32x4*)MIX;
        for (size_t i = (size_t)blockIdx.x * 512 + tid; i < (size_t)ML * 64; i += (size_t)G * 512) { const size_t r = i >> 6, c = i & 63; dst[r * 128 + c] = srcA[r * 64 + c]; dst[r * 128 + 64 + c] = srcB[r * 64 + c]; }
    }
#endif
    SEAM(3);
    if (IN(4)) { hgrn_passB(a, G); }
    SEAM(4);
    if (IN(5)) {
#ifndef SKIP5A
        for (int u = blockIdx.x; u < 512; u += G) {
            int bh, qb;
            if (G == 256) { const int xcd = blockIdx.x & 7, cu = blockIdx.x >> 3, i = u >> 8; bh = xcd * 4 + i * 2 + (cu >> 4); qb = cu & 15; }
            else { bh = u >> 4; qb = u & 15; }
            const int b = bh >> 2, h = bh & 3;
            att::attn_body(Qb + ((size_t)bh * SEQ + qb * 256) * 192, Kb + (size_t)bh * KVL * 192, Vb + (size_t)bh * KVL * 128,
                           MIX + ((size_t)b * SEQ + qb * 256) * 1024 + h * 128, KVL, ldsc);
        }
#endif
#ifndef SKIP5B
        for (int it = blockIdx.x; it < 2048; it += G) hgrn_passC(a, ldsc, it);
#endif
    }
#ifdef EXPM
    if (IN(5)) { const u32x4* src = (const u32x4*)(ws + WS_A); u32x4* dst = (u32x4*)MIX;
        for (size_t i = (size_t)blockIdx.x * 512 + tid; i < (size_t)ML * 128; i += (size_t)G * 512) dst[i] = src[i]; }
#endif
    SEAM(5);
    if (IN(6)) {
        pg8::Gemm g{MIX, (const bf16_t*)(ws + WS_WOUT), ML, 1024, 1024}; pg8::StaticOrder S; S.init(ML, 1024, G, (int)blockIdx.x);
        EpiRes E{a.x, a.out, MOD + 2048};
        pg8::gemm_phase<EpiRes, pg8::StaticOrder, true, true>(ldsl, g, S, E);
    }
    SEAM(6);
    if (IN(7)) {
        for (int r = gw; r < ML; r += NGW) {
            const float* md = MOD + (size_t)(r >> 12) * 6144;
            row_norm_mod_bf16(a.out + (size_t)r * 1024, a.g_ffn, md + 3072, md + 4096, Hb + (size_t)r * 1024, lane);
        }
    }
    SEAM(7);
    if (IN(8)) {
        pg8::Gemm g{Hb, (const bf16_t*)(ws + WS_WGU), ML, 2 * DFF, 1024}; pg8::StaticOrder S; S.init(ML, 2 * DFF, G, (int)blockIdx.x);
        EpiSwiglu E{(bf16_t*)(ws + WS_ACT)};
        pg8::gemm_phase<EpiSwiglu, pg8::StaticOrder, true, true>(ldsl, g, S, E);
    }
    SEAM(8);
    if (IN(9)) {
        pg8::Gemm g{(const bf16_t*)(ws + WS_ACT), (const bf16_t*)(ws + WS_WDN), ML, 1024, DFF}; pg8::StaticOrder S; S.init(ML, 1024, G, (int)blockIdx.x);
        EpiRes E{a.out, a.out, MOD + 5120};
        pg8::gemm_phase<EpiRes, pg8::StaticOrder, true, true>(ldsl, g, S, E);
    }
    SEAM(9);
    if (IN(10)) {
        for (int r = gw; r < ML; r += NGW) row_norm_f32(a.out + (size_t)r * 1024, a.g_final, lane);
    }
#ifdef EXTRA_SYNCS
    if (hi - lo > 5) { for (int i_ = 0; i_ < EXTRA_SYNCS; ++i_) grid.sync(); }
#endif
#ifdef PROBE_PHASE
    if (a.ph_lo == 11) {
        for (int u = blockIdx.x; u < 512; u += G) {
            int bh, qb;
            if (G == 256) { const int xcd = blockIdx.x & 7, cu = blockIdx.x >> 3, i = u >> 8; bh = xcd * 4 + i * 2 + (cu >> 4); qb = cu & 15; }
            else { bh = u >> 4; qb = u & 15; }
            const int b = bh >> 2, h = bh & 3;
            att::attn_body(Qb + ((size_t)bh * SEQ + qb * 256) * 192, Kb + (size_t)bh * KVL * 192, Vb + (size_t)bh * KVL * 128,
                           MIX + ((size_t)b * SEQ + qb * 256) * 1024 + h * 128, KVL, ldsc);
        }
    }
    if (a.ph_lo == 12) { for (int it = blockIdx.x; it < 2048; it += G) hgrn_passC(a, ldsc, it); }
    if (a.ph_lo == 13) { for (int it = blockIdx.x; it < 2 * 32 * NCH; it += G) hgrn_passA(a, ldsc, it); }
#endif
#undef IN
#undef SEAM
}

#ifndef PROBE_REPS
#define PROBE_REPS 1
#endif
#ifndef MK_PER_PHASE
#define MK_PER_PHASE 0
#endif
extern "C" void kernel_launch(void* const* d_in, const int* in_sizes, int n_in, void* d_out, int out_size, void* d_ws, size_t ws_size, hipStream_t stream) {
    static int grid = 0;
    if (grid == 0) {
        if (n_in != 21 || out_size != ML * DM || ws_size < WS_END) { fprintf(stderr, "kernel_launch: unexpected shapes (n_in %d out %d ws %zu)\n", n_in, out_size, ws_size); grid = -1; return; }
        int dev = 0, cus = 0, per_cu = 0;
        hipGetDevice(&dev); hipDeviceGetAttribute(&cus, hipDeviceAttributeMultiprocessorCount, dev);
        if (hipFuncSetAttribute((const void*)fwd_megakernel, hipFuncAttributeMaxDynamicSharedMemorySize, LDS_BYTES) != hipSuccess) { fprintf(stderr, "kernel_launch: hipFuncSetAttribute failed\n"); grid = -1; return; }
        if (hipOccupancyMaxActiveBlocksPerMultiprocessor(&per_cu, (const void*)fwd_megakernel, 512, LDS_BYTES) != hipSuccess || per_cu < 1) { fprintf(stderr, "kernel_launch: occupancy query says %d\n", per_cu); per_cu = 1; }
        (void)hipGetLastError();
        grid = cus * 1;
        fprintf(stderr, "kernel_launch: grid %d (per_cu %d)\n", grid, per_cu);
    }
    if (grid < 0) return;
    (void)hipMemsetAsync((char*)d_ws + WS_BAR, 0, 16384, stream);
    Args a{};
    const float** ap = (const float**)&a;
    for (int i = 0; i < 21; ++i) ap[i] = (const float*)d_in[i];
    a.out = (float*)d_out; a.ws = (unsigned char*)d_ws;
#if MK_PER_PHASE
    for (int ph = 0; ph < 11; ++ph) {
        a.ph_lo = ph; a.ph_hi = ph + 1;
        hipLaunchKernelGGL(fwd_megakernel, dim3(grid), dim3(512), LDS_BYTES, stream, a);
    }
#else
#ifdef PROBE_PHASE
    for (int pr_ = 0; pr_ < PROBE_REPS; ++pr_) { a.ph_lo = PROBE_PHASE; a.ph_hi = PROBE_PHASE + 1; hipLaunchKernelGGL(fwd_megakernel, dim3(grid), dim3(512), LDS_BYTES, stream, a); }
#endif
    a.ph_lo = 0; a.ph_hi = 11;
    void* args[] = {&a};
    hipError_t e = hipLaunchCooperativeKernel((const void*)fwd_megakernel, dim3(grid), dim3(512), args, LDS_BYTES, stream);
    if (e != hipSuccess) fprintf(stderr, "cooperative launch failed: %s (grid %d)\n", hipGetErrorString(e), grid);
#endif
}
```

Baseline: 1.931 ms.

## Batch row norms four per wave, prefetch HGRN pass-A inputs, store cumulative gates

Row-norm phases now have each wave handle four rows at once, interleaving their loads and shuffle reductions to raise memory-level parallelism. HGRN pass A becomes a persistent loop that prefetches the next item's gate and value data into registers while the current item computes. Pass A also overwrites the gate buffer with quantized cumulative log-gates (16-bit fixed point), so pass C reads precomputed cumsums instead of recomputing them with an extra sync. This adds register pressure, and the fixed-point gate encoding changes numerical precision and clamps at the 16-bit range.

Result: faster. 1.808 ms (-6.4%).

```diff
diff --git a/kernel.hip b/kernel.hip
--- a/kernel.hip
+++ b/kernel.hip
@@ -270,32 +270,58 @@
     }
 }
 
-__device__ __forceinline__ void row_norm_mod_bf16(const float* src, const float* g, const float* sh, const float* sc, bf16_t* dst, int lane) {
-    const f32x4* xr = (const f32x4*)src + lane;
-    f32x4 v[4]; float s = 0.f;
-#pragma unroll
-    for (int j = 0; j < 4; ++j) { v[j] = xr[64 * j]; s += (v[j].x * v[j].x + v[j].y * v[j].y) + (v[j].z * v[j].z + v[j].w * v[j].w); }
-    const float rstd = rsqrtf(wave_sum(s) * (1.f / 1024.f) + EPS);
-    u32x2* o8 = (u32x2*)dst + lane;
-#pragma unroll
-    for (int j = 0; j < 4; ++j) {
-        const f32x4 gg = ((const f32x4*)g)[lane + 64 * j], s1 = ((const f32x4*)sc)[lane + 64 * j], s0 = ((const f32x4*)sh)[lane + 64 * j];
-        const f32x4 y = v[j] * rstd * gg * (s1 + 1.f) + s0;
-        u32x2 w; w.x = pk2(y.x, y.y); w.y = pk2(y.z, y.w); o8[64 * j] = w;
-    }
-}
-__device__ __forceinline__ void row_norm_f32(float* row, const float* g, int lane) {
-    f32x4* xr = (f32x4*)row + lane;
-    f32x4 v[4]; float s = 0.f;
-#pragma unroll
-    for (int j = 0; j < 4; ++j) { v[j] = xr[64 * j]; s += (v[j].x * v[j].x + v[j].y * v[j].y) + (v[j].z * v[j].z + v[j].w * v[j].w); }
-    const float rstd = rsqrtf(wave_sum(s) * (1.f / 1024.f) + EPS);
-#pragma unroll
-    for (int j = 0; j < 4; ++j) { f32x4 o = v[j] * rstd * ((const f32x4*)g)[lane + 64 * j];
+template <int NR>
+__device__ __forceinline__ void rows_norm_mod_bf16(const float* const (&src)[NR], const float* g, const float* const (&md)[NR], int shoff, bf16_t* const (&dst)[NR], const bool (&ok)[NR], int lane) {
+    f32x4 v[NR][4]; float s[NR];
+#pragma unroll
+    for (int i = 0; i < NR; ++i) { s[i] = 0.f; if (ok[i]) {
+#pragma unroll
+        for (int j = 0; j < 4; ++j) v[i][j] = ((const f32x4*)src[i])[lane + 64 * j]; } }
+#pragma unroll
+    for (int i = 0; i < NR; ++i) if (ok[i]) {
+#pragma unroll
+        for (int j = 0; j < 4; ++j) s[i] += (v[i][j].x * v[i][j].x + v[i][j].y * v[i][j].y) + (v[i][j].z * v[i][j].z + v[i][j].w * v[i][j].w); }
+#pragma unroll
+    for (int o = 1; o < 64; o <<= 1) {
+#pragma unroll
+        for (int i = 0; i < NR; ++i) s[i] += __shfl_xor(s[i], o); }
+#pragma unroll
+    for (int i = 0; i < NR; ++i) if (ok[i]) {
+        const float rstd = rsqrtf(s[i] * (1.f / 1024.f) + EPS);
+        u32x2* o8 = (u32x2*)dst[i] + lane;
+#pragma unroll
+        for (int j = 0; j < 4; ++j) {
+            const f32x4 gg = ((const f32x4*)g)[lane + 64 * j], s1 = ((const f32x4*)(md[i] + shoff + 1024))[lane + 64 * j], s0 = ((const f32x4*)(md[i] + shoff))[lane + 64 * j];
+            const f32x4 y = v[i][j] * rstd * gg * (s1 + 1.f) + s0;
+            u32x2 w; w.x = pk2(y.x, y.y); w.y = pk2(y.z, y.w); o8[64 * j] = w;
+        }
+    }
+}
+template <int NR>
+__device__ __forceinline__ void rows_norm_f32(float* const (&row)[NR], const float* g, int lane) {
+    f32x4 v[NR][4]; float s[NR];
+#pragma unroll
+    for (int i = 0; i < NR; ++i) { s[i] = 0.f;
+#pragma unroll
+        for (int j = 0; j < 4; ++j) v[i][j] = ((const f32x4*)row[i])[lane + 64 * j]; }
+#pragma unroll
+    for (int i = 0; i < NR; ++i) {
+#pragma unroll
+        for (int j = 0; j < 4; ++j) s[i] += (v[i][j].x * v[i][j].x + v[i][j].y * v[i][j].y) + (v[i][j].z * v[i][j].z + v[i][j].w * v[i][j].w); }
+#pragma unroll
+    for (int o = 1; o < 64; o <<= 1) {
+#pragma unroll
+        for (int i = 0; i < NR; ++i) s[i] += __shfl_xor(s[i], o); }
+#pragma unroll
+    for (int i = 0; i < NR; ++i) {
+        const float rstd = rsqrtf(s[i] * (1.f / 1024.f) + EPS);
+#pragma unroll
+        for (int j = 0; j < 4; ++j) { f32x4 o = v[i][j] * rstd * ((const f32x4*)g)[lane + 64 * j];
 #ifdef SANITIZE
-        o.x = __builtin_isfinite(o.x) ? o.x : 1000.f; o.y = __builtin_isfinite(o.y) ? o.y : 1000.f; o.z = __builtin_isfinite(o.z) ? o.z : 1000.f; o.w = __builtin_isfinite(o.w) ? o.w : 1000.f;
-#endif
-        xr[64 * j] = o; }
+            o.x = __builtin_isfinite(o.x) ? o.x : 1000.f; o.y = __builtin_isfinite(o.y) ? o.y : 1000.f; o.z = __builtin_isfinite(o.z) ? o.z : 1000.f; o.w = __builtin_isfinite(o.w) ? o.w : 1000.f;
+#endif
+            ((f32x4*)row[i])[lane + 64 * j] = o; }
+    }
 }
 
 __device__ __forceinline__ void rope8(float (&v)[8], int fq, const float* rc, const float* rs, int pos, bool apply) {
@@ -599,78 +625,82 @@
     if (p < 4) return ML + b * CTXL + 64 * (dir ? 3 - p : p);
     return b * SEQ + 64 * (dir ? 63 - (p - 4) : p - 4);
 }
-__device__ __forceinline__ void hgrn_cumsum(const _Float16* G, int k, int qd, int dir, float* qt, float (&gv)[16], float (&bl)[16], float& tot, float& bref) {
-#pragma unroll
-    for (int i = 0; i < 16; ++i) gv[i] = (float)G[(size_t)(16 * qd + i) * 512 + k];
-    float run = 0.f;
-    if (dir == 0) {
-#pragma unroll
-        for (int i = 0; i < 16; ++i) { run += gv[i]; bl[i] = run; }
-    } else {
-#pragma unroll
-        for (int i = 15; i >= 0; --i) { run += gv[i]; bl[i] = run; }
-    }
-    qt[qd * 128 + k] = run;
-    __syncthreads();
-    const float q0 = qt[k], q1 = qt[128 + k], q2 = qt[256 + k], q3 = qt[384 + k];
-    tot = (q0 + q1) + (q2 + q3);
-    float off;
-    if (dir == 0) { off = (qd > 0 ? q0 : 0.f) + (qd > 1 ? q1 : 0.f) + (qd > 2 ? q2 : 0.f); bref = q0 + q1; }
-    else          { off = (qd < 3 ? q3 : 0.f) + (qd < 2 ? q2 : 0.f) + (qd < 1 ? q1 : 0.f); bref = q2 + q3; }
-#pragma unroll
-    for (int i = 0; i < 16; ++i) bl[i] += off;
-}
-__device__ __forceinline__ void hgrn_passA(const Args& a, char* lds, int item) {
+__device__ __forceinline__ void passA_ptrs(const Args& a, int item, int& dir, int& bh, int& p, size_t& goff) {
+    dir = item / (32 * NCH); const int rem = item % (32 * NCH); bh = rem / NCH; p = rem % NCH;
+    const int row0 = hgrn_chunk_row0(dir, bh >> 2, p);
+    goff = (size_t)row0 * 512 + (bh & 3) * 128;
+}
+__device__ __forceinline__ void passA_load(const Args& a, int item, int k, int qd, unsigned (&graw)[16], unsigned (&vraw)[16]) {
+    int dir, bh, p; size_t goff; passA_ptrs(a, item, dir, bh, p, goff);
+    const unsigned short* G = (const unsigned short*)(a.ws + (dir ? WS_GB : WS_GF)) + goff;
+    const bf16_t* Vp = (const bf16_t*)(a.ws + WS_HI) + goff;
+#pragma unroll
+    for (int i = 0; i < 16; ++i) { graw[i] = G[(size_t)(16 * qd + i) * 512 + k]; vraw[i] = Vp[(size_t)(16 * qd + i) * 512 + k]; }
+}
+__device__ __forceinline__ void hgrn_passA_loop(const Args& a, char* lds, int G_) {
     const int tid = threadIdx.x, wave = tid >> 6, lane = tid & 63, r32 = lane & 31, hi = lane >> 5;
-    const int dir = item / (32 * NCH), rem = item % (32 * NCH), bh = rem / NCH, p = rem % NCH, b = bh >> 2, h = bh & 3;
-#ifdef EXPR_SKIPCTX
-    if (p < 4) return;
-#endif
-#ifdef EXPR_ONLYCTX
-    if (p >= 4) return;
-#endif
-    const int row0 = hgrn_chunk_row0(dir, b, p);
-    const _Float16* G = (const _Float16*)(a.ws + (dir ? WS_GB : WS_GF)) + (size_t)row0 * 512 + h * 128;
-    const bf16_t* Vp = (const bf16_t*)(a.ws + WS_HI) + (size_t)row0 * 512 + h * 128;
     char* Kt = lds; char* Vt = lds + 128 * 144; float* qt = (float*)(lds + 2 * 128 * 144);
     const int k = tid & 127, qd = tid >> 7;
-    float gv[16], bl[16], tot, bref;
-    hgrn_cumsum(G, k, qd, dir, qt, gv, bl, tot, bref);
-    unsigned kw[8], vw[8];
-#pragma unroll
-    for (int i = 0; i < 8; ++i) {
-        const float k0 = (1.f - __expf(gv[2 * i])) * __expf(tot - bl[2 * i]), k1 = (1.f - __expf(gv[2 * i + 1])) * __expf(tot - bl[2 * i + 1]);
-        kw[i] = pk2(k0, k1);
-        vw[i] = (unsigned)Vp[(size_t)(16 * qd + 2 * i) * 512 + k] | ((unsigned)Vp[(size_t)(16 * qd + 2 * i + 1) * 512 + k] << 16);
-    }
-    *(u32x4*)(Kt + k * 144 + qd * 32) = (u32x4){kw[0], kw[1], kw[2], kw[3]}; *(u32x4*)(Kt + k * 144 + qd * 32 + 16) = (u32x4){kw[4], kw[5], kw[6], kw[7]};
-    *(u32x4*)(Vt + k * 144 + qd * 32) = (u32x4){vw[0], vw[1], vw[2], vw[3]}; *(u32x4*)(Vt + k * 144 + qd * 32 + 16) = (u32x4){vw[4], vw[5], vw[6], vw[7]};
-    const size_t slot = (size_t)(dir * 32 + bh) * NCH + p;
-    if (qd == 0) ((float*)(a.ws + WS_DG))[slot * 128 + k] = __expf(tot);
-    __syncthreads();
-    const int kb = wave >> 1, vb0 = (wave & 1) * 2;
-    f32x16 acc0 = {}, acc1 = {};
-#pragma unroll
-    for (int ks = 0; ks < 4; ++ks) {
-        const bf16x8 af = *(const bf16x8*)(Kt + (32 * kb + r32) * 144 + ks * 32 + hi * 16);
-        const bf16x8 b0 = *(const bf16x8*)(Vt + (32 * vb0 + r32) * 144 + ks * 32 + hi * 16);
-        const bf16x8 b1 = *(const bf16x8*)(Vt + (32 * (vb0 + 1) + r32) * 144 + ks * 32 + hi * 16);
-        acc0 = __builtin_amdgcn_mfma_f32_32x32x16_bf16(af, b0, acc0, 0, 0, 0);
-        acc1 = __builtin_amdgcn_mfma_f32_32x32x16_bf16(af, b1, acc1, 0, 0, 0);
-    }
-    bf16_t* Lt = (bf16_t*)(a.ws + WS_A) + slot * 16384;
-#pragma unroll
-    for (int rg = 0; rg < 4; ++rg) {
-        const int k4 = 32 * kb + 8 * rg + 4 * hi;
-        u32x2 w0, w1; w0.x = pk2(acc0[4 * rg], acc0[4 * rg + 1]); w0.y = pk2(acc0[4 * rg + 2], acc0[4 * rg + 3]);
-        w1.x = pk2(acc1[4 * rg], acc1[4 * rg + 1]); w1.y = pk2(acc1[4 * rg + 2], acc1[4 * rg + 3]);
-#ifdef EXPT1
-        w0.x = 0x3f803f80u; w0.y = 0x3f803f80u; w1.x = 0x3f803f80u; w1.y = 0x3f803f80u;
-#endif
-        *(u32x2*)(Lt + (size_t)(32 * vb0 + r32) * 128 + k4) = w0;
-        *(u32x2*)(Lt + (size_t)(32 * (vb0 + 1) + r32) * 128 + k4) = w1;
-    }
-    __syncthreads();
+    constexpr int NIT = 2 * 32 * NCH;
+    unsigned graw[16], vraw[16];
+    if ((int)blockIdx.x < NIT) passA_load(a, blockIdx.x, k, qd, graw, vraw);
+    for (int item = blockIdx.x; item < NIT; item += G_) {
+        int dir, bh, p; size_t goff; passA_ptrs(a, item, dir, bh, p, goff);
+        float gv[16], bl[16];
+#pragma unroll
+        for (int i = 0; i < 16; ++i) gv[i] = (float)__builtin_bit_cast(_Float16, (unsigned short)graw[i]);
+        float run = 0.f;
+        if (dir == 0) {
+#pragma unroll
+            for (int i = 0; i < 16; ++i) { run += gv[i]; bl[i] = run; }
+        } else {
+#pragma unroll
+            for (int i = 15; i >= 0; --i) { run += gv[i]; bl[i] = run; }
+        }
+        qt[qd * 128 + k] = run;
+        __syncthreads();
+        const float q0 = qt[k], q1 = qt[128 + k], q2 = qt[256 + k], q3 = qt[384 + k];
+        const float tot = (q0 + q1) + (q2 + q3);
+        float off;
+        if (dir == 0) off = (qd > 0 ? q0 : 0.f) + (qd > 1 ? q1 : 0.f) + (qd > 2 ? q2 : 0.f);
+        else          off = (qd < 3 ? q3 : 0.f) + (qd < 2 ? q2 : 0.f) + (qd < 1 ? q1 : 0.f);
+        unsigned short* Gw = (unsigned short*)(a.ws + (dir ? WS_GB : WS_GF)) + goff;
+        unsigned kw[8], vw[8];
+#pragma unroll
+        for (int i = 0; i < 16; ++i) { bl[i] += off; Gw[(size_t)(16 * qd + i) * 512 + k] = (unsigned short)fminf(65535.f, rintf(bl[i] * -1024.f)); }
+#pragma unroll
+        for (int i = 0; i < 8; ++i) {
+            const float k0 = (1.f - __expf(gv[2 * i])) * __expf(tot - bl[2 * i]), k1 = (1.f - __expf(gv[2 * i + 1])) * __expf(tot - bl[2 * i + 1]);
+            kw[i] = pk2(k0, k1);
+            vw[i] = vraw[2 * i] | (vraw[2 * i + 1] << 16);
+        }
+        *(u32x4*)(Kt + k * 144 + qd * 32) = (u32x4){kw[0], kw[1], kw[2], kw[3]}; *(u32x4*)(Kt + k * 144 + qd * 32 + 16) = (u32x4){kw[4], kw[5], kw[6], kw[7]};
+        *(u32x4*)(Vt + k * 144 + qd * 32) = (u32x4){vw[0], vw[1], vw[2], vw[3]}; *(u32x4*)(Vt + k * 144 + qd * 32 + 16) = (u32x4){vw[4], vw[5], vw[6], vw[7]};
+        const size_t slot = (size_t)(dir * 32 + bh) * NCH + p;
+        if (qd == 0) ((float*)(a.ws + WS_DG))[slot * 128 + k] = __expf(tot);
+        if (item + G_ < NIT) passA_load(a, item + G_, k, qd, graw, vraw);
+        __syncthreads();
+        const int kb = wave >> 1, vb0 = (wave & 1) * 2;
+        f32x16 acc0 = {}, acc1 = {};
+#pragma unroll
+        for (int ks = 0; ks < 4; ++ks) {
+            const bf16x8 af = *(const bf16x8*)(Kt + (32 * kb + r32) * 144 + ks * 32 + hi * 16);
+            const bf16x8 b0 = *(const bf16x8*)(Vt + (32 * vb0 + r32) * 144 + ks * 32 + hi * 16);
+            const bf16x8 b1 = *(const bf16x8*)(Vt + (32 * (vb0 + 1) + r32) * 144 + ks * 32 + hi * 16);
+            acc0 = __builtin_amdgcn_mfma_f32_32x32x16_bf16(af, b0, acc0, 0, 0, 0);
+            acc1 = __builtin_amdgcn_mfma_f32_32x32x16_bf16(af, b1, acc1, 0, 0, 0);
+        }
+        bf16_t* Lt = (bf16_t*)(a.ws + WS_A) + slot * 16384;
+#pragma unroll
+        for (int rg = 0; rg < 4; ++rg) {
+            const int k4 = 32 * kb + 8 * rg + 4 * hi;
+            u32x2 w0, w1; w0.x = pk2(acc0[4 * rg], acc0[4 * rg + 1]); w0.y = pk2(acc0[4 * rg + 2], acc0[4 * rg + 3]);
+            w1.x = pk2(acc1[4 * rg], acc1[4 * rg + 1]); w1.y = pk2(acc1[4 * rg + 2], acc1[4 * rg + 3]);
+            *(u32x2*)(Lt + (size_t)(32 * vb0 + r32) * 128 + k4) = w0;
+            *(u32x2*)(Lt + (size_t)(32 * (vb0 + 1) + r32) * 128 + k4) = w1;
+        }
+        __syncthreads();
+    }
 }
 __device__ __forceinline__ void hgrn_passB(const Args& a, int G) {
     bf16_t* LS = (bf16_t*)(a.ws + WS_A); const float* DG = (const float*)(a.ws + WS_DG);
@@ -692,115 +722,114 @@
         }
     }
 }
+__device__ __forceinline__ float b16f(unsigned v) { return (float)v * (-1.f / 1024.f); }
+__device__ __forceinline__ unsigned u16at(const u32x4 (&v)[2], int e) { const unsigned w = v[e >> 3][(e & 7) >> 1]; return (e & 1) ? (w >> 16) : (w & 0xffffu); }
+struct PassCDir { u32x4 bt[2], bn[2], br[2], S[4]; };
+__device__ __forceinline__ void passC_load_dir(const Args& a, int dir, int bh, int lc, int row0, int h, int tok, int ks, int tid, PassCDir& D) {
+    const unsigned short* B = (const unsigned short*)(a.ws + (dir ? WS_GB : WS_GF)) + (size_t)row0 * 512 + h * 128 + ks;
+    const int nb = dir ? (tok < 63 ? tok + 1 : 63) : (tok > 0 ? tok - 1 : 0), rf = dir ? 32 : 31;
+    D.bt[0] = *(const u32x4*)(B + (size_t)tok * 512); D.bt[1] = *(const u32x4*)(B + (size_t)tok * 512 + 8);
+    D.bn[0] = *(const u32x4*)(B + (size_t)nb * 512);  D.bn[1] = *(const u32x4*)(B + (size_t)nb * 512 + 8);
+    D.br[0] = *(const u32x4*)(B + (size_t)rf * 512);  D.br[1] = *(const u32x4*)(B + (size_t)rf * 512 + 8);
+    const int p = dir ? 4 + 63 - lc : 4 + lc;
+    const u32x4* Sg = (const u32x4*)((const bf16_t*)(a.ws + WS_A) + ((size_t)(dir * 32 + bh) * NCH + p) * 16384);
+#pragma unroll
+    for (int i = 0; i < 4; ++i) D.S[i] = Sg[tid + 512 * i];
+}
+__device__ __forceinline__ void passC_ops(const PassCDir& D, bool has_nb, const u32x4 (&q)[2], char* St, char* Qd, char* Qd2, char* Kd2, int tok, int ks, int tid) {
+    float qd_[16], qd2_[16], kd2_[16];
+#pragma unroll
+    for (int e = 0; e < 16; ++e) {
+        const float b = b16f(u16at(D.bt, e)), nbv = has_nb ? b16f(u16at(D.bn, e)) : 0.f, bref = b16f(u16at(D.br, e));
+        const float g = b - nbv, d = b - bref, qv = bf2f(u16at(q, e));
+        qd_[e] = qv * __expf(b); qd2_[e] = qv * __expf(d); kd2_[e] = (1.f - __expf(g)) * __expf(-d);
+    }
+#pragma unroll
+    for (int hlf = 0; hlf < 2; ++hlf) {
+        u32x4 w;
+        w.x = pk2(qd_[8 * hlf + 0], qd_[8 * hlf + 1]); w.y = pk2(qd_[8 * hlf + 2], qd_[8 * hlf + 3]); w.z = pk2(qd_[8 * hlf + 4], qd_[8 * hlf + 5]); w.w = pk2(qd_[8 * hlf + 6], qd_[8 * hlf + 7]);
+        *(u32x4*)(Qd + tok * 272 + ks * 2 + hlf * 16) = w;
+        w.x = pk2(qd2_[8 * hlf + 0], qd2_[8 * hlf + 1]); w.y = pk2(qd2_[8 * hlf + 2], qd2_[8 * hlf + 3]); w.z = pk2(qd2_[8 * hlf + 4], qd2_[8 * hlf + 5]); w.w = pk2(qd2_[8 * hlf + 6], qd2_[8 * hlf + 7]);
+        *(u32x4*)(Qd2 + tok * 272 + ks * 2 + hlf * 16) = w;
+        w.x = pk2(kd2_[8 * hlf + 0], kd2_[8 * hlf + 1]); w.y = pk2(kd2_[8 * hlf + 2], kd2_[8 * hlf + 3]); w.z = pk2(kd2_[8 * hlf + 4], kd2_[8 * hlf + 5]); w.w = pk2(kd2_[8 * hlf + 6], kd2_[8 * hlf + 7]);
+        *(u32x4*)(Kd2 + tok * 272 + ks * 2 + hlf * 16) = w;
+    }
+#pragma unroll
+    for (int i = 0; i < 4; ++i) { const int id = tid + 512 * i; *(u32x4*)(St + (id >> 4) * 272 + (id & 15) * 16) = D.S[i]; }
+}
+__device__ __forceinline__ void passC_mma1(f32x16& o, int dir, const char* St, const char* Qd, const char* Qd2, const char* Kd2, char* Pb, int wave, int r32, int hi) {
+    const int rb = wave >> 2, cb = wave & 3, tr = (wave & 3) >> 1, tc = wave & 1;
+    f32x16 pacc = {};
+#pragma unroll
+    for (int kk = 0; kk < 8; ++kk) {
+        const bf16x8 af = *(const bf16x8*)(Qd + (32 * rb + r32) * 272 + kk * 32 + hi * 16);
+        const bf16x8 bf = *(const bf16x8*)(St + (32 * cb + r32) * 272 + kk * 32 + hi * 16);
+        o = __builtin_amdgcn_mfma_f32_32x32x16_bf16(af, bf, o, 0, 0, 0);
+        const bf16x8 a2 = *(const bf16x8*)(Qd2 + (32 * tr + r32) * 272 + kk * 32 + hi * 16);
+        const bf16x8 b2 = *(const bf16x8*)(Kd2 + (32 * tc + r32) * 272 + kk * 32 + hi * 16);
+        pacc = __builtin_amdgcn_mfma_f32_32x32x16_bf16(a2, b2, pacc, 0, 0, 0);
+    }
+    if (wave < 4) {
+#pragma unroll
+        for (int r = 0; r < 16; ++r) {
+            const int t = 32 * tr + att::crow(r, hi), s_ = 32 * tc + r32;
+            const bool keep = dir ? (s_ >= t) : (s_ <= t);
+            *(bf16_t*)(Pb + t * 144 + s_ * 2) = (bf16_t)f2bf(keep ? pacc[r] : 0.f);
+        }
+    }
+}
+__device__ __forceinline__ void passC_mma2(f32x16& o, const char* Pb, const char* Vt, int wave, int r32, int hi) {
+    const int rb = wave >> 2, cb = wave & 3;
+#pragma unroll
+    for (int ks = 0; ks < 4; ++ks) {
+        const bf16x8 af = *(const bf16x8*)(Pb + (32 * rb + r32) * 144 + ks * 32 + hi * 16);
+        const bf16x8 bf = *(const bf16x8*)(Vt + (32 * cb + r32) * 144 + ks * 32 + hi * 16);
+        o = __builtin_amdgcn_mfma_f32_32x32x16_bf16(af, bf, o, 0, 0, 0);
+    }
+}
 __device__ __forceinline__ void hgrn_passC(const Args& a, char* lds, int item) {
     const int tid = threadIdx.x, wave = tid >> 6, lane = tid & 63, r32 = lane & 31, hi = lane >> 5;
     const int bh = item >> 6, lc = item & 63, b = bh >> 2, h = bh & 3;
     const int row0 = b * SEQ + 64 * lc;
-    char* St = lds; char* Qd = lds + 34816; char* Qd2 = lds + 52224; char* Kd2 = lds + 69632; char* Vt = lds + 87040; char* Bs = lds + 105472;
-    float* qt = (float*)(lds + 138240); float* brefs = (float*)(lds + 140288);
-    const int k = tid & 127, qd = tid >> 7;
+    char* St = lds; char* Qd = lds + 34816; char* Qd2 = lds + 52224; char* Kd2 = lds + 69632; char* Vt = lds + 87040; char* Pb = lds + 105472; float* Os = (float*)(lds + 34816);
+    const int tok = tid >> 3, ks = (tid & 7) * 16;
+    const size_t roff = (size_t)(row0 + tok) * 512 + h * 128 + ks;
+    u32x4 q[2], vv[2], hg[2];
+    { const bf16_t* Qp = (const bf16_t*)(a.ws + WS_HQ) + roff; q[0] = *(const u32x4*)Qp; q[1] = *(const u32x4*)(Qp + 8);
+      const bf16_t* Vp = (const bf16_t*)(a.ws + WS_HI) + roff; vv[0] = *(const u32x4*)Vp; vv[1] = *(const u32x4*)(Vp + 8);
+      const bf16_t* Hp = (const bf16_t*)(a.ws + WS_HG) + roff; hg[0] = *(const u32x4*)Hp; hg[1] = *(const u32x4*)(Hp + 8); }
+    PassCDir D0, D1;
+    passC_load_dir(a, 0, bh, lc, row0, h, tok, ks, tid, D0);
+    passC_load_dir(a, 1, bh, lc, row0, h, tok, ks, tid, D1);
+#pragma unroll
+    for (int e = 0; e < 16; ++e) *(bf16_t*)(Vt + (ks + e) * 144 + tok * 2) = (bf16_t)u16at(vv, e);
+    passC_ops(D0, tok > 0, q, St, Qd, Qd2, Kd2, tok, ks, tid);
+    __syncthreads();
+    f32x16 o = {};
+    passC_mma1(o, 0, St, Qd, Qd2, Kd2, Pb, wave, r32, hi);
+    __syncthreads();
+    passC_mma2(o, Pb, Vt, wave, r32, hi);
+    passC_ops(D1, tok < 63, q, St, Qd, Qd2, Kd2, tok, ks, tid);
+    __syncthreads();
+    passC_mma1(o, 1, St, Qd, Qd2, Kd2, Pb, wave, r32, hi);
+    __syncthreads();
+    passC_mma2(o, Pb, Vt, wave, r32, hi);
     {
-        const bf16_t* Vp = (const bf16_t*)(a.ws + WS_HI) + (size_t)row0 * 512 + h * 128;
-        unsigned vw[8];
-#pragma unroll
-        for (int i = 0; i < 8; ++i) vw[i] = (unsigned)Vp[(size_t)(16 * qd + 2 * i) * 512 + k] | ((unsigned)Vp[(size_t)(16 * qd + 2 * i + 1) * 512 + k] << 16);
-        *(u32x4*)(Vt + k * 144 + qd * 32) = (u32x4){vw[0], vw[1], vw[2], vw[3]}; *(u32x4*)(Vt + k * 144 + qd * 32 + 16) = (u32x4){vw[4], vw[5], vw[6], vw[7]};
-    }
-    const int rb = wave >> 2, cb = wave & 3;
-    f32x16 o = {};
-#pragma unroll 1
-    for (int dir = 0; dir < 2; ++dir) {
-        const int p = dir ? 4 + 63 - lc : 4 + lc;
-        const size_t slot = (size_t)(dir * 32 + bh) * NCH + p;
-        {
-            const u32x4* Sg = (const u32x4*)((const bf16_t*)(a.ws + WS_A) + slot * 16384);
-#pragma unroll
-            for (int i = 0; i < 4; ++i) { const int id = tid + 512 * i; *(u32x4*)(St + (id >> 4) * 272 + (id & 15) * 16) = Sg[id]; }
-        }
-        const _Float16* G = (const _Float16*)(a.ws + (dir ? WS_GB : WS_GF)) + (size_t)row0 * 512 + h * 128;
-        {
-            float gv[16], bl[16], tot, bref;
-            hgrn_cumsum(G, k, qd, dir, qt, gv, bl, tot, bref);
-#pragma unroll
-            for (int i = 0; i < 16; ++i) ((float*)Bs)[(16 * qd + i) * 128 + k] = bl[i];
-            if (qd == 0) brefs[k] = bref;
-        }
-        __syncthreads();
-        {
-            const int tok = tid >> 3, ks = (tid & 7) * 16;
-            typedef _Float16 h8 __attribute__((ext_vector_type(8)));
-            const h8 g0 = *(const h8*)(G + (size_t)tok * 512 + ks), g1 = *(const h8*)(G + (size_t)tok * 512 + ks + 8);
-            const bf16_t* Qp = (const bf16_t*)(a.ws + WS_HQ) + (size_t)(row0 + tok) * 512 + h * 128 + ks;
-            const u32x4 q0 = *(const u32x4*)Qp, q1 = *(const u32x4*)(Qp + 8);
-            float qd_[16], qd2_[16], kd2_[16];
-#pragma unroll
-            for (int e = 0; e < 16; ++e) {
-                const float g = e < 8 ? (float)g0[e & 7] : (float)g1[e & 7];
-                const unsigned qw = e < 8 ? q0[(e & 7) >> 1] : q1[(e & 7) >> 1];
-                const float q = bf2f((e & 1) ? (qw >> 16) : (qw & 0xffffu));
-                const float bb = ((const float*)Bs)[tok * 128 + ks + e], d = bb - brefs[ks + e];
-                qd_[e] = q * __expf(bb); qd2_[e] = q * __expf(d); kd2_[e] = (1.f - __expf(g)) * __expf(-d);
-            }
-#pragma unroll
-            for (int hlf = 0; hlf < 2; ++hlf) {
-                u32x4 w;
-                w.x = pk2(qd_[8 * hlf + 0], qd_[8 * hlf + 1]); w.y = pk2(qd_[8 * hlf + 2], qd_[8 * hlf + 3]); w.z = pk2(qd_[8 * hlf + 4], qd_[8 * hlf + 5]); w.w = pk2(qd_[8 * hlf + 6], qd_[8 * hlf + 7]);
-                *(u32x4*)(Qd + tok * 272 + ks * 2 + hlf * 16) = w;
-                w.x = pk2(qd2_[8 * hlf + 0], qd2_[8 * hlf + 1]); w.y = pk2(qd2_[8 * hlf + 2], qd2_[8 * hlf + 3]); w.z = pk2(qd2_[8 * hlf + 4], qd2_[8 * hlf + 5]); w.w = pk2(qd2_[8 * hlf + 6], qd2_[8 * hlf + 7]);
-                *(u32x4*)(Qd2 + tok * 272 + ks * 2 + hlf * 16) = w;
-                w.x = pk2(kd2_[8 * hlf + 0], kd2_[8 * hlf + 1]); w.y = pk2(kd2_[8 * hlf + 2], kd2_[8 * hlf + 3]); w.z = pk2(kd2_[8 * hlf + 4], kd2_[8 * hlf + 5]); w.w = pk2(kd2_[8 * hlf + 6], kd2_[8 * hlf + 7]);
-                *(u32x4*)(Kd2 + tok * 272 + ks * 2 + hlf * 16) = w;
-            }
-        }
-        __syncthreads();
-        const int tr = (wave & 3) >> 1, tc = wave & 1;
-        f32x16 pacc = {};
-#pragma unroll
-        for (int kk = 0; kk < 8; ++kk) {
-            const bf16x8 af = *(const bf16x8*)(Qd + (32 * rb + r32) * 272 + kk * 32 + hi * 16);
-            const bf16x8 bf = *(const bf16x8*)(St + (32 * cb + r32) * 272 + kk * 32 + hi * 16);
-            o = __builtin_amdgcn_mfma_f32_32x32x16_bf16(af, bf, o, 0, 0, 0);
-            const bf16x8 a2 = *(const bf16x8*)(Qd2 + (32 * tr + r32) * 272 + kk * 32 + hi * 16);
-            const bf16x8 b2 = *(const bf16x8*)(Kd2 + (32 * tc + r32) * 272 + kk * 32 + hi * 16);
-            pacc = __builtin_amdgcn_mfma_f32_32x32x16_bf16(a2, b2, pacc, 0, 0, 0);
-        }
-        if (wave < 4) {
-#pragma unroll
-            for (int r = 0; r < 16; ++r) {
-                const int t = 32 * tr + att::crow(r, hi), s = 32 * tc + r32;
-                const bool keep = dir ? (s >= t) : (s <= t);
-                *(bf16_t*)(Bs + t * 144 + s * 2) = (bf16_t)f2bf(keep ? pacc[r] : 0.f);
-            }
-        }
-        __syncthreads();
-#pragma unroll
-        for (int ks = 0; ks < 4; ++ks) {
-            const bf16x8 af = *(const bf16x8*)(Bs + (32 * rb + r32) * 144 + ks * 32 + hi * 16);
-            const bf16x8 bf = *(const bf16x8*)(Vt + (32 * cb + r32) * 144 + ks * 32 + hi * 16);
-            o = __builtin_amdgcn_mfma_f32_32x32x16_bf16(af, bf, o, 0, 0, 0);
-        }
-        __syncthreads();
-    }
-#pragma unroll
-    for (int r = 0; r < 16; ++r) ((float*)Bs)[(32 * rb + att::crow(r, hi)) * 128 + 32 * cb + r32] = o[r];
+        const int rb = wave >> 2, cb = wave & 3;
+#pragma unroll
+        for (int r = 0; r < 16; ++r) Os[(32 * rb + att::crow(r, hi)) * 128 + 32 * cb + r32] = o[r];
+    }
     __syncthreads();
     {
-        const int tok = tid >> 3, vs = (tid & 7) * 16;
         float ov[16]; float ss = 0.f;
 #pragma unroll
-        for (int e = 0; e < 16; ++e) { ov[e] = ((const float*)Bs)[tok * 128 + vs + e]; ss += ov[e] * ov[e]; }
+        for (int e = 0; e < 16; ++e) { ov[e] = Os[tok * 128 + ks + e]; ss += ov[e] * ov[e]; }
         ss += __shfl_xor(ss, 1); ss += __shfl_xor(ss, 2); ss += __shfl_xor(ss, 4);
         const float rstd = rsqrtf(ss * (1.f / 128.f) + EPS);
-        const bf16_t* Hg = (const bf16_t*)(a.ws + WS_HG) + (size_t)(row0 + tok) * 512 + h * 128 + vs;
-        const u32x4 h0 = *(const u32x4*)Hg, h1 = *(const u32x4*)(Hg + 8);
         float res[16];
 #pragma unroll
-        for (int e = 0; e < 16; ++e) {
-            const unsigned hw = e < 8 ? h0[(e & 7) >> 1] : h1[(e & 7) >> 1];
-            const float hg = bf2f((e & 1) ? (hw >> 16) : (hw & 0xffffu));
-            res[e] = ov[e] * rstd * a.g_on[vs + e] * (hg * sigmoidf_(hg));
-        }
-        bf16_t* Mx = (bf16_t*)(a.ws + WS_MIX) + (size_t)(row0 + tok) * 1024 + 512 + h * 128 + vs;
+        for (int e = 0; e < 16; ++e) { const float hv = bf2f(u16at(hg, e)); res[e] = ov[e] * rstd * a.g_on[ks + e] * (hv * sigmoidf_(hv)); }
+        bf16_t* Mx = (bf16_t*)(a.ws + WS_MIX) + (size_t)(row0 + tok) * 1024 + 512 + h * 128 + ks;
         u32x4 w;
         w.x = pk2(res[0], res[1]); w.y = pk2(res[2], res[3]); w.z = pk2(res[4], res[5]); w.w = pk2(res[6], res[7]); *(u32x4*)Mx = w;
         w.x = pk2(res[8], res[9]); w.y = pk2(res[10], res[11]); w.z = pk2(res[12], res[13]); w.w = pk2(res[14], res[15]); *(u32x4*)(Mx + 8) = w;
@@ -912,10 +941,12 @@
     if (IN(0)) { p0_prologue(a, ldsc, G); }
     SEAM(0);
     if (IN(1)) {
-        for (int r = gw; r < MT; r += NGW) {
-            const bool lat = r < ML; const float* src = lat ? a.x + (size_t)r * 1024 : a.ctx + (size_t)(r - ML) * 1024;
-            const float* md = MOD + (size_t)(lat ? (r >> 12) : 8) * 6144;
-            row_norm_mod_bf16(src, a.g_mix, md, md + 1024, Hb + (size_t)r * 1024, lane);
+        for (int r0 = gw; r0 < MT; r0 += 4 * NGW) {
+            const float* src[4]; const float* md[4]; bf16_t* dst[4]; bool ok[4];
+#pragma unroll
+            for (int i = 0; i < 4; ++i) { const int r = r0 + i * NGW; ok[i] = r < MT; const int rr = ok[i] ? r : r0; const bool lat = rr < ML;
+                src[i] = lat ? a.x + (size_t)rr * 1024 : a.ctx + (size_t)(rr - ML) * 1024; md[i] = MOD + (size_t)(lat ? (rr >> 12) : 8) * 6144; dst[i] = Hb + (size_t)rr * 1024; }
+            rows_norm_mod_bf16<4>(src, a.g_mix, md, 0, dst, ok, lane);
         }
     }
 #ifdef ZERO_MIX
@@ -940,7 +971,7 @@
           pg8::gemm_phase<EpiKV, pg8::StaticOrder, true, true>(ldsl, g, S, E); }
 #endif
 #ifndef SKIP3C
-        for (int it = blockIdx.x; it < 2 * 32 * NCH; it += G) hgrn_passA(a, ldsc, it);
+        hgrn_passA_loop(a, ldsc, G);
 #endif
     }
 #ifdef EXPJ
@@ -979,9 +1010,12 @@
     }
     SEAM(6);
     if (IN(7)) {
-        for (int r = gw; r < ML; r += NGW) {
-            const float* md = MOD + (size_t)(r >> 12) * 6144;
-            row_norm_mod_bf16(a.out + (size_t)r * 1024, a.g_ffn, md + 3072, md + 4096, Hb + (size_t)r * 1024, lane);
+        for (int r0 = gw; r0 < ML; r0 += 4 * NGW) {
+            const float* src[4]; const float* md[4]; bf16_t* dst[4]; bool ok[4];
+#pragma unroll
+            for (int i = 0; i < 4; ++i) { const int r = r0 + i * NGW; ok[i] = r < ML; const int rr = ok[i] ? r : r0;
+                src[i] = a.out + (size_t)rr * 1024; md[i] = MOD + (size_t)(rr >> 12) * 6144; dst[i] = Hb + (size_t)rr * 1024; }
+            rows_norm_mod_bf16<4>(src, a.g_ffn, md, 3072, dst, ok, lane);
         }
     }
     SEAM(7);
@@ -998,7 +1032,11 @@
     }
     SEAM(9);
     if (IN(10)) {
-        for (int r = gw; r < ML; r += NGW) row_norm_f32(a.out + (size_t)r * 1024, a.g_final, lane);
+        if (ML % (4 * NGW) == 0) { for (int r0 = gw; r0 < ML; r0 += 4 * NGW) { float* rows[4];
+#pragma unroll
+            for (int i = 0; i < 4; ++i) rows[i] = a.out + (size_t)(r0 + i * NGW) * 1024;
+            rows_norm_f32<4>(rows, a.g_final, lane); } }
+        else { for (int r = gw; r < ML; r += NGW) { float* rows[1] = {a.out + (size_t)r * 1024}; rows_norm_f32<1>(rows, a.g_final, lane); } }
     }
 #ifdef EXTRA_SYNCS
     if (hi - lo > 5) { for (int i_ = 0; i_ < EXTRA_SYNCS; ++i_) grid.sync(); }
@@ -1015,7 +1053,7 @@
         }
     }
     if (a.ph_lo == 12) { for (int it = blockIdx.x; it < 2048; it += G) hgrn_passC(a, ldsc, it); }
-    if (a.ph_lo == 13) { for (int it = blockIdx.x; it < 2 * 32 * NCH; it += G) hgrn_passA(a, ldsc, it); }
+    if (a.ph_lo == 13) { hgrn_passA_loop(a, ldsc, G); }
 #endif
 #undef IN
 #undef SEAM
```
